# Performance work log

Measured on AMD Instinct MI355X. Metric: run time of the kernel, lower is better.

The kernel has to match this reference:

```python
"""Bidirectional hybrid encoder trunk: DEPTH layers of a Griffin-style parallel gated merge
of a multi-scale retention mixer (chunkwise-recurrent, bidirectional) and an S5 diagonal
state-space mixer (bidirectional associative scan), each followed by a SwiGLU FFN.
Pre-RMSNorm sub-layers, plain residual adds, final RMSNorm.

Inputs: x (BATCH, SEQ, D_MODEL) float32 plus per-layer parameters stacked on a leading
DEPTH axis. Output: (BATCH, SEQ, D_MODEL).
"""
import math
import jax
import jax.numpy as jnp
from jax import lax

D_MODEL = 2048
BATCH = 8
SEQ = 2048
DEPTH = 2

RET_HEADS = 4
RET_QK_DIM = 256
RET_V_DIM = D_MODEL // RET_HEADS
RET_QK_WIDTH = RET_HEADS * RET_QK_DIM
CHUNK = 128
ROPE_BASE = 10000.0
SSM_GROUP = 16
SSM_GROUPS = D_MODEL // SSM_GROUP
SSM_STATE = 64
DT_MIN = 0.001
DT_MAX = 0.1
D_FF = ((8 * D_MODEL // 3 + 255) // 256) * 256
IN_WIDTH = 2 * RET_QK_WIDTH + 5 * D_MODEL
EPS = 1e-6


def rms_norm(x, g):
    xf = x.astype(jnp.float32)
    y = xf * lax.rsqrt(jnp.mean(xf * xf, axis=-1, keepdims=True) + EPS)
    return (y * g.astype(jnp.float32)).astype(x.dtype)


def rotary(x):
    L = x.shape[1]
    half = x.shape[-1] // 2
    inv = 1.0 / (ROPE_BASE ** (jnp.arange(half, dtype=jnp.float32) / half))
    ang = jnp.arange(L, dtype=jnp.float32)[:, None] * inv[None, :]
    cos = jnp.cos(ang)[None, :, None, :]
    sin = jnp.sin(ang)[None, :, None, :]
    xf = x.astype(jnp.float32)
    x1, x2 = xf[..., :half], xf[..., half:]
    return jnp.concatenate([x1 * cos - x2 * sin, x1 * sin + x2 * cos], axis=-1)


def retention(q, k, v, log_gamma):
    """Bidirectional multi-scale retention, chunkwise-recurrent form.
    q,k: (B,L,H,dk) f32; v: (B,L,H,dv); log_gamma: (2,H) forward/backward log decays.
    y_n = sum_m D(n,m) (q_n . k_m) v_m with D = gamma_f^(n-m) for m<=n, gamma_b^(m-n) for m>n.
    """
    f32 = jnp.float32
    b, l, h, dk = q.shape
    dv = v.shape[-1]
    nc = l // CHUNK
    q = q.reshape(b, nc, CHUNK, h, dk)
    k = (k * dk ** -0.5).reshape(b, nc, CHUNK, h, dk)
    v = v.astype(f32).reshape(b, nc, CHUNK, h, dv)
    lg = log_gamma.astype(f32)
    lg_f, lg_b = lg[0], lg[1]
    t = jnp.arange(CHUNK, dtype=f32)
    diff = t[:, None] - t[None, :]
    dmat = jnp.exp(jnp.where(diff >= 0, lg_f[:, None, None] * diff, -lg_b[:, None, None] * diff))
    scores = jnp.einsum('bnthd,bnshd->bnhts', q, k) * dmat
    y = jnp.einsum('bnhts,bnshe->bnthe', scores, v)
    kf = k * jnp.exp(lg_f[None, :] * (CHUNK - 1.0 - t)[:, None])[:, :, None]
    kb = k * jnp.exp(lg_b[None, :] * t[:, None])[:, :, None]
    kv_f = jnp.einsum('bnshd,bnshe->nbhde', kf, v)
    kv_b = jnp.einsum('bnshd,bnshe->nbhde', kb, v)
    decay_f = jnp.exp(lg_f * CHUNK)[None, :, None, None]
    decay_b = jnp.exp(lg_b * CHUNK)[None, :, None, None]

    def step_f(s, kv):
        return decay_f * s + kv, s

    def step_b(s, kv):
        return decay_b * s + kv, s

    zero = jnp.zeros((b, h, dk, dv), f32)
    _, s_f = lax.scan(step_f, zero, kv_f)
    _, s_b = lax.scan(step_b, zero, kv_b, reverse=True)
    qf = q * jnp.exp(lg_f[None, :] * (t[:, None] + 1.0))[:, :, None]
    qb = q * jnp.exp(lg_b[None, :] * (CHUNK - t)[:, None])[:, :, None]
    y = y + jnp.einsum('bnthd,nbhde->bnthe', qf, s_f) + jnp.einsum('bnthd,nbhde->bnthe', qb, s_b)
    return y.reshape(b, l, h, dv)


def _linear_recurrence(e1, e2):
    a1, b1 = e1
    a2, b2 = e2
    return a1 * a2, a2 * b1 + b2


def s5_direction(u, a_re, a_im, log_dt, b_re, b_im, c_re, c_im, reverse):
    """One direction of the grouped MIMO S5 scan.
    u: (B,L,G,Hg) f32; a_*: (G,P); log_dt: (G,); b_*: (G,P,Hg); c_*: (G,Hg,P).
    Returns Re(C x_t): (B,L,G,Hg).
    """
    f32 = jnp.float32
    lam = lax.complex(a_re.astype(f32), a_im.astype(f32))
    dt = jnp.exp(log_dt.astype(f32))[:, None]
    lam_bar = jnp.exp(lam * dt)
    b_c = lax.complex(b_re.astype(f32), b_im.astype(f32))
    b_bar = ((lam_bar - 1.0) / lam)[:, :, None] * b_c
    bu = lax.complex(jnp.einsum('blgh,gph->blgp', u, jnp.real(b_bar)),
                     jnp.einsum('blgh,gph->blgp', u, jnp.imag(b_bar)))
    a = jnp.broadcast_to(lam_bar, bu.shape)
    _, xs = lax.associative_scan(_linear_recurrence, (a, bu), axis=1, reverse=reverse)
    return (jnp.einsum('blgp,ghp->blgh', jnp.real(xs), c_re.astype(f32))
            - jnp.einsum('blgp,ghp->blgh', jnp.imag(xs), c_im.astype(f32)))


def hybrid_mixer(h, w_in, log_gamma, a_re, a_im, log_dt, b_re, b_im, c_re, c_im,
                 d_skip, w_glu, b_glu, w_out):
    bsz, l, _ = h.shape
    dt_in = h.dtype
    proj = h @ w_in
    cuts = [RET_QK_WIDTH, 2 * RET_QK_WIDTH, 2 * RET_QK_WIDTH + D_MODEL,
            2 * RET_QK_WIDTH + 2 * D_MODEL, 2 * RET_QK_WIDTH + 3 * D_MODEL,
            2 * RET_QK_WIDTH + 4 * D_MODEL]
    q, k, v, g, u, gate_r, gate_s = jnp.split(proj, cuts, axis=-1)

    q = rotary(q.reshape(bsz, l, RET_HEADS, RET_QK_DIM))
    k = rotary(k.reshape(bsz, l, RET_HEADS, RET_QK_DIM))
    v = v.reshape(bsz, l, RET_HEADS, RET_V_DIM)
    y = retention(q, k, v, log_gamma)
    y = y * lax.rsqrt(jnp.mean(y * y, axis=-1, keepdims=True) + EPS)
    ret_out = jax.nn.silu(g.astype(jnp.float32)) * y.reshape(bsz, l, D_MODEL)

    uf = u.astype(jnp.float32)
    ug = uf.reshape(bsz, l, SSM_GROUPS, SSM_GROUP)
    ys = (s5_direction(ug, a_re[0], a_im[0], log_dt[0], b_re[0], b_im[0], c_re[0], c_im[0], False)
          + s5_direction(ug, a_re[1], a_im[1], log_dt[1], b_re[1], b_im[1], c_re[1], c_im[1], True))
    ys = ys.reshape(bsz, l, D_MODEL) + d_skip.astype(jnp.float32) * uf
    ys = jax.nn.gelu(ys).astype(dt_in)
    ssm_out = ys * jax.nn.sigmoid(ys @ w_glu + b_glu)

    merged = (jax.nn.sigmoid(gate_r) * ret_out.astype(dt_in)
              + jax.nn.sigmoid(gate_s) * ssm_out)
    return merged @ w_out


def swiglu(h, w_gate, w_up, w_down):
    return (jax.nn.silu(h @ w_gate) * (h @ w_up)) @ w_down


def setup_inputs(seed: int = 0) -> dict:
    key = jax.random.key(seed)
    ks = jax.random.split(key, 24)
    f32 = jnp.float32
    G, P, Hg = SSM_GROUPS, SSM_STATE, SSM_GROUP
    nrm = lambda k, shape, scale: jax.random.normal(k, shape, f32) * scale
    x = nrm(ks[0], (BATCH, SEQ, D_MODEL), 1.0)
    ln_mix_g = 1.0 + nrm(ks[1], (DEPTH, D_MODEL), 0.02)
    w_in = nrm(ks[2], (DEPTH, D_MODEL, IN_WIDTH), D_MODEL ** -0.5)
    base_lg = jnp.log(1.0 - 2.0 ** (-5.0 - jnp.arange(RET_HEADS, dtype=f32)))
    ret_log_gamma = base_lg[None, None, :] * (1.0 + nrm(ks[3], (DEPTH, 2, RET_HEADS), 0.05))
    n = jnp.arange(P, dtype=f32)
    ssm_a_re = -0.5 + nrm(ks[4], (DEPTH, 2, G, P), 0.01)
    ssm_a_im = math.pi * n[None, None, None, :] + nrm(ks[5], (DEPTH, 2, G, P), 0.01)
    ssm_log_dt = jax.random.uniform(ks[6], (DEPTH, 2, G), f32,
                                    math.log(DT_MIN), math.log(DT_MAX))
    ssm_b_re = nrm(ks[7], (DEPTH, 2, G, P, Hg), (2.0 * Hg) ** -0.5)
    ssm_b_im = nrm(ks[8], (DEPTH, 2, G, P, Hg), (2.0 * Hg) ** -0.5)
    ssm_c_re = nrm(ks[9], (DEPTH, 2, G, Hg, P), (2.0 * P) ** -0.5)
    ssm_c_im = nrm(ks[10], (DEPTH, 2, G, Hg, P), (2.0 * P) ** -0.5)
    ssm_d = nrm(ks[11], (DEPTH, D_MODEL), 1.0)
    w_glu = nrm(ks[12], (DEPTH, D_MODEL, D_MODEL), D_MODEL ** -0.5)
    b_glu = nrm(ks[13], (DEPTH, D_MODEL), 0.01)
    w_out = nrm(ks[14], (DEPTH, D_MODEL, D_MODEL), D_MODEL ** -0.5)
    ln_ffn_g = 1.0 + nrm(ks[15], (DEPTH, D_MODEL), 0.02)
    w_ffn_gate = nrm(ks[16], (DEPTH, D_MODEL, D_FF), D_MODEL ** -0.5)
    w_ffn_up = nrm(ks[17], (DEPTH, D_MODEL, D_FF), D_MODEL ** -0.5)
    w_ffn_down = nrm(ks[18], (DEPTH, D_FF, D_MODEL), D_FF ** -0.5)
    ln_final_g = 1.0 + nrm(ks[19], (D_MODEL,), 0.02)
    return {"x": x, "ln_mix_g": ln_mix_g, "w_in": w_in, "ret_log_gamma": ret_log_gamma,
            "ssm_a_re": ssm_a_re, "ssm_a_im": ssm_a_im, "ssm_log_dt": ssm_log_dt,
            "ssm_b_re": ssm_b_re, "ssm_b_im": ssm_b_im, "ssm_c_re": ssm_c_re,
            "ssm_c_im": ssm_c_im, "ssm_d": ssm_d, "w_glu": w_glu, "b_glu": b_glu,
            "w_out": w_out, "ln_ffn_g": ln_ffn_g, "w_ffn_gate": w_ffn_gate,
            "w_ffn_up": w_ffn_up, "w_ffn_down": w_ffn_down, "ln_final_g": ln_final_g}


def reference(x, ln_mix_g, w_in, ret_log_gamma, ssm_a_re, ssm_a_im, ssm_log_dt,
              ssm_b_re, ssm_b_im, ssm_c_re, ssm_c_im, ssm_d, w_glu, b_glu, w_out,
              ln_ffn_g, w_ffn_gate, w_ffn_up, w_ffn_down, ln_final_g):
    for i in range(DEPTH):
        h = rms_norm(x, ln_mix_g[i])
        x = x + hybrid_mixer(h, w_in[i], ret_log_gamma[i], ssm_a_re[i], ssm_a_im[i],
                             ssm_log_dt[i], ssm_b_re[i], ssm_b_im[i], ssm_c_re[i],
                             ssm_c_im[i], ssm_d[i], w_glu[i], b_glu[i], w_out[i])
        h = rms_norm(x, ln_ffn_g[i])
        x = x + swiglu(h, w_ffn_gate[i], w_ffn_up[i], w_ffn_down[i])
    return rms_norm(x, ln_final_g)
```

## Files before the change

kernel.hip:

```cpp
#include <hip/hip_runtime.h>
#include <hip/hip_cooperative_groups.h>
#include <cstdio>
namespace cg = cooperative_groups;

#ifndef PH_MASK
#define PH_MASK 0x7ff
#endif
#ifndef MULTI_LAUNCH
#define MULTI_LAUNCH 1
#endif

#define LAS __attribute__((address_space(3)))
typedef unsigned short bf16_t;
typedef short bf16x8 __attribute__((ext_vector_type(8)));
typedef float f32x4 __attribute__((ext_vector_type(4)));
typedef unsigned u32x4 __attribute__((ext_vector_type(4)));
typedef unsigned u32x2 __attribute__((ext_vector_type(2)));

constexpr int M_TOK = 16384, DM = 2048, SEQ = 2048, DFF = 5632;
constexpr float EPS = 1e-6f;
constexpr int BM = 256, BK = 64, HALF = 128, HTB = HALF * BK * 2, STAGE_BYTES = 8 * HTB, NXCD = 8, WGM = 8;
constexpr int LDS_BYTES = STAGE_BYTES;
constexpr int NPHASE = 21;

constexpr size_t MiB = 1048576;
constexpr size_t WS_WIN = 0, WS_WGLU = 48 * MiB, WS_WOUT = 56 * MiB, WS_ROPE = 64 * MiB, WS_YSQ = 66 * MiB;
constexpr size_t WS_Q = 67 * MiB, WS_K = 99 * MiB, WS_Y = WS_Q, WS_VT = 131 * MiB;
constexpr size_t WS_G = 195 * MiB, WS_U = 259 * MiB, WS_GR = 323 * MiB, WS_GS = 387 * MiB;
constexpr size_t WS_WGU = WS_G, WS_WD = WS_G + 44 * MiB;
constexpr size_t WS_P = 451 * MiB, WS_H = WS_P, WS_YPART = WS_P, WS_MERGED = WS_P, WS_HMID = WS_P + 64 * MiB;
constexpr size_t WS_END = 707 * MiB;
static_assert(WS_GR - WS_U == WS_U - WS_G && WS_GS - WS_GR == WS_U - WS_G, "G U GR GS spacing");

struct Params { const float* in[20]; float* out; unsigned char* ws; int ph_lo, ph_hi; };
typedef const __attribute__((address_space(4))) Params CParams;

__device__ __forceinline__ unsigned cvt_pk_bf16(float lo, float hi) { unsigned r; asm("v_cvt_pk_bf16_f32 %0, %1, %2" : "=v"(r) : "v"(lo), "v"(hi)); return r; }
__device__ __forceinline__ float bf_lo(unsigned u) { return __uint_as_float(u << 16); }
__device__ __forceinline__ float bf_hi(unsigned u) { return __uint_as_float(u & 0xffff0000u); }
__device__ __forceinline__ float fast_sigmoid(float x) { return __builtin_amdgcn_rcpf(1.0f + __builtin_amdgcn_exp2f(-1.44269504f * x)); }
__device__ __forceinline__ float wave_sum(float v) {
#pragma unroll
    for (int o = 1; o < 64; o <<= 1) v += __shfl_xor(v, o);
    return v;
}
__device__ __forceinline__ void sincos_acc(float th, float& s, float& c) {
    const double t = (double)th; const double k = rint(t * 0.15915494309189535); const double r = fma(-k, 6.283185307179586, t);
    const double r2 = r * r; double ts = r, ss = r, tc = 1.0, cs = 1.0;
#pragma unroll
    for (int n = 1; n <= 14; ++n) { ts *= -r2 * (1.0 / (double)((2 * n) * (2 * n + 1))); ss += ts; tc *= -r2 * (1.0 / (double)((2 * n - 1) * (2 * n))); cs += tc; }
    s = (float)ss; c = (float)cs;
}

__host__ __device__ __forceinline__ int lds_byte(int r, int c) { const int st = (r >> 4) * 2 + (c >> 5), rr = r & 15, cc = c & 31, ob = rr * 64 + cc * 2; return st * 1024 + (ob ^ (((ob >> 9) & 1) << 5)); }
__host__ __device__ __forceinline__ void stage_rc(int b, int& R, int& C) { const int st = b / 1024, sb = b % 1024, swz = sb ^ (((sb >> 9) & 1) << 5); R = (st >> 1) * 16 + swz / 64; C = (st & 1) * 32 + (swz % 64) / 2; }
__host__ __device__ __forceinline__ int perm32(int rho) { const int n = rho >> 4, i = rho & 15; return 8 * (i >> 2) + 4 * n + (i & 3); }

struct GemmD {
    const bf16_t* A; const bf16_t* Bt;
    int lda, ldb, K, nM, nN, nZ, zdiv, pad;
    long long sA1, sA2, sB1, sB2;
};
__device__ __forceinline__ bool unit_at(const GemmD& g, int G, int c, int i, int& pm, int& pn, int& z) {
    const long long L = (long long)i * G + c; const int per = g.nM * g.nN; if (L >= (long long)per * g.nZ) return false;
    z = (int)(L / per); int wgid = (int)(L % per);
    { const int q = per / NXCD, r = per % NXCD, xcd = wgid % NXCD, off = wgid / NXCD; wgid = (xcd < r ? xcd * (q + 1) : r * (q + 1) + (xcd - r) * q) + off; }
    const int nig = WGM * g.nN, gid = wgid / nig, fm = gid * WGM, gsz = (g.nM - fm) < WGM ? (g.nM - fm) : WGM;
    pm = fm + ((wgid % nig) % gsz); pn = (wgid % nig) / gsz; return true;
}

template <class Epi>
__device__ __forceinline__ void gemm_phase(LAS unsigned char* lds, const GemmD g, const Epi& E, int G, int c) {
    int tid_ = threadIdx.x; asm volatile("" : "+v"(tid_));
    const int tid = tid_, wid = __builtin_amdgcn_readfirstlane(tid >> 6), lane = tid & 63, wr = wid >> 2, wc = wid & 3, fr = lane & 15, fq = lane >> 4;
    const int K = g.K, nt = K / BK;
    unsigned voffA[2], voffB[2];
#pragma unroll
    for (int i = 0; i < 2; ++i) { int R, C; stage_rc(tid * 16 + i * 8192, R, C); const int Rb = Epi::PERM ? ((R & ~31) + perm32(R & 31)) : R;
        voffA[i] = (unsigned)(R * g.lda + C) * 2u; voffB[i] = (unsigned)(Rb * g.ldb + C) * 2u; }
    const size_t kstep = (size_t)(BK * 2);
    const size_t hstepA = (size_t)HALF * g.lda * 2, hstepB = (size_t)HALF * g.ldb * 2;
    const unsigned ldsw = (unsigned)wid * 1024u;
    const int aoff = lds_byte(wr * 64 + fr, fq * 8), boff = lds_byte(wc * 32 + fr, fq * 8);
#define PG8_SA(b, h) (((b) * 2 + (h)) * HTB)
#define PG8_SB(b, h) ((4 + (b) * 2 + (h)) * HTB)
#define PG8_STAGE(bufoff, gbase, voff) do { _Pragma("unroll") for (int _i = 0; _i < 2; ++_i) \
        __builtin_amdgcn_global_load_lds((const unsigned*)((const char*)(gbase) + (voff)[_i]), (LAS unsigned*)(lds + (bufoff) + ldsw + _i * 8192), 16, 0, 0); } while (0)
#define PG8_LDA(dst, b, h) do { _Pragma("unroll") for (int m = 0; m < 4; ++m) _Pragma("unroll") for (int k = 0; k < 2; ++k) dst[m][k] = *(const LAS bf16x8*)(lds + PG8_SA(b, h) + aoff + m * 2048 + k * 1024); } while (0)
#define PG8_LDB(dst, b, h) do { _Pragma("unroll") for (int n = 0; n < 2; ++n) _Pragma("unroll") for (int k = 0; k < 2; ++k) dst[n][k] = *(const LAS bf16x8*)(lds + PG8_SB(b, h) + boff + n * 2048 + k * 1024); } while (0)
#define PG8_MMA(ai, bj, At, Bt) do { __builtin_amdgcn_s_setprio(1); _Pragma("unroll") for (int m = 0; m < 4; ++m) _Pragma("unroll") for (int n = 0; n < 2; ++n) _Pragma("unroll") for (int k = 0; k < 2; ++k) \
        acc[ai][bj][m][n] = __builtin_amdgcn_mfma_f32_16x16x32_bf16(Bt[n][k], At[m][k], acc[ai][bj][m][n], 0, 0, 0); __builtin_amdgcn_s_setprio(0); } while (0)
#define PG8_WAIT_V(n) asm volatile("s_waitcnt vmcnt(" #n ")" ::: "memory")
#define PG8_WAIT_L(n) asm volatile("s_waitcnt lgkmcnt(" #n ")" ::: "memory")
#define PG8_BAR __builtin_amdgcn_s_barrier()
#define PG8_SCHED __builtin_amdgcn_sched_barrier(0)
#define PG8_APTR(z_, pm_) ((const char*)g.A + 2 * ((size_t)((z_) / g.zdiv) * (size_t)g.sA1 + (size_t)((z_) % g.zdiv) * (size_t)g.sA2 + (size_t)(pm_) * BM * g.lda))
#define PG8_BPTR(z_, pn_) ((const char*)g.Bt + 2 * ((size_t)((z_) / g.zdiv) * (size_t)g.sB1 + (size_t)((z_) % g.zdiv) * (size_t)g.sB2 + (size_t)(pn_) * BM * g.ldb))
    int cpm, cpn, cz, npm = 0, npn = 0, nz = 0, ui = 0;
    if (!unit_at(g, G, c, 0, cpm, cpn, cz)) return;
    f32x4 acc[2][2][4][2];
#pragma unroll
    for (int a = 0; a < 2; ++a)
#pragma unroll
        for (int b = 0; b < 2; ++b)
#pragma unroll
            for (int m = 0; m < 4; ++m)
#pragma unroll
                for (int n = 0; n < 2; ++n) acc[a][b][m][n] = (f32x4){0.f, 0.f, 0.f, 0.f};
    bf16x8 At[4][2], B0[2][2], B1[2][2];
    const char* cA = PG8_APTR(cz, cpm); const char* cB = PG8_BPTR(cz, cpn);
    PG8_STAGE(PG8_SB(0, 0), cB, voffB); PG8_STAGE(PG8_SA(0, 0), cA, voffA); PG8_STAGE(PG8_SB(0, 1), cB + hstepB, voffB); PG8_STAGE(PG8_SA(0, 1), cA + hstepA, voffA);
    if (wr == 1) PG8_BAR;
    PG8_WAIT_V(4); PG8_BAR;
    PG8_STAGE(PG8_SB(1, 0), cB + kstep, voffB); PG8_STAGE(PG8_SA(1, 0), cA + kstep, voffA); PG8_STAGE(PG8_SB(1, 1), cB + hstepB + kstep, voffB);
    PG8_WAIT_V(6); PG8_BAR;
    for (;;) {
        const bool has_next = unit_at(g, G, c, ui + 1, npm, npn, nz);
        const char* nA = has_next ? PG8_APTR(nz, npm) : cA; const char* nB = has_next ? PG8_BPTR(nz, npn) : cB;
        for (int t = 0; t < nt; t += 2) {
            const bool last = (t == nt - 2);
            const char* a1 = cA + (size_t)(t + 1) * kstep;
            const char* a2 = last ? nA : cA + (size_t)(t + 2) * kstep; const char* b2 = last ? nB : cB + (size_t)(t + 2) * kstep;
            const char* a3 = a2 + kstep; const char* b3 = b2 + kstep;
            PG8_LDB(B0, 0, 0); PG8_SCHED; PG8_LDA(At, 0, 0); PG8_STAGE(PG8_SA(1, 1), a1 + hstepA, voffA);
            PG8_WAIT_L(8); PG8_BAR; PG8_WAIT_L(0); PG8_MMA(0, 0, At, B0); PG8_BAR; PG8_SCHED;
            PG8_LDB(B1, 0, 1); PG8_STAGE(PG8_SB(0, 0), b2, voffB);
            PG8_BAR; PG8_WAIT_L(0); PG8_MMA(0, 1, At, B1); PG8_BAR;
            PG8_LDA(At, 0, 1); PG8_STAGE(PG8_SA(0, 0), a2, voffA);
            PG8_BAR; PG8_WAIT_L(0); PG8_MMA(1, 0, At, B0); PG8_BAR; PG8_SCHED;
            PG8_STAGE(PG8_SB(0, 1), b2 + hstepB, voffB);
            PG8_WAIT_V(6); PG8_BAR; PG8_MMA(1, 1, At, B1); PG8_BAR;
            PG8_LDB(B0, 1, 0); PG8_SCHED; PG8_LDA(At, 1, 0); PG8_STAGE(PG8_SA(0, 1), a2 + hstepA, voffA);
            PG8_WAIT_L(8); PG8_BAR; PG8_WAIT_L(0); PG8_MMA(0, 0, At, B0); PG8_BAR; PG8_SCHED;
            PG8_LDB(B1, 1, 1); PG8_STAGE(PG8_SB(1, 0), b3, voffB);
            PG8_BAR; PG8_WAIT_L(0); PG8_MMA(0, 1, At, B1); PG8_BAR;
            PG8_LDA(At, 1, 1); PG8_STAGE(PG8_SA(1, 0), a3, voffA);
            PG8_BAR; PG8_WAIT_L(0); PG8_MMA(1, 0, At, B0); PG8_BAR; PG8_SCHED;
            PG8_STAGE(PG8_SB(1, 1), b3 + hstepB, voffB);
            PG8_WAIT_V(6); PG8_BAR; PG8_MMA(1, 1, At, B1); PG8_BAR;
        }
        E(acc, cpm, cpn, cz, wr, wc, fr, fq);
        if (!has_next) break;
#pragma unroll
        for (int a = 0; a < 2; ++a)
#pragma unroll
            for (int b = 0; b < 2; ++b)
#pragma unroll
                for (int m = 0; m < 4; ++m)
#pragma unroll
                    for (int n = 0; n < 2; ++n) acc[a][b][m][n] = (f32x4){0.f, 0.f, 0.f, 0.f};
        cpm = npm; cpn = npn; cz = nz; cA = nA; cB = nB; ++ui;
    }
    PG8_WAIT_V(0);
    if (wr == 0) PG8_BAR;
    PG8_BAR;
#undef PG8_SA
#undef PG8_SB
#undef PG8_STAGE
#undef PG8_LDA
#undef PG8_LDB
#undef PG8_MMA
#undef PG8_WAIT_V
#undef PG8_WAIT_L
#undef PG8_BAR
#undef PG8_SCHED
#undef PG8_APTR
#undef PG8_BPTR
}

typedef const f32x4 (&AccRef)[2][2][4][2];

__device__ __forceinline__ u32x4 pack8(f32x4 v0, f32x4 v1) { u32x4 w; w.x = cvt_pk_bf16(v0[0], v0[1]); w.y = cvt_pk_bf16(v0[2], v0[3]); w.z = cvt_pk_bf16(v1[0], v1[1]); w.w = cvt_pk_bf16(v1[2], v1[3]); return w; }

struct EpiIn {
    static constexpr bool PERM = true;
    bf16_t *Q, *G; const float* rc; const float* rs;
    __device__ __forceinline__ void operator()(AccRef acc, int pm, int pn, int z, int wr, int wc, int fr, int fq) const {
        const int row0 = pm * BM + wr * 64 + fr, cw = wc * 32 + 8 * fq;
        if (pn < 8) {
            bf16_t* base = Q + (size_t)(pn >= 4 ? 1 : 0) * ((WS_K - WS_Q) / 2); const int head = pn & 3; const float sc = (pn >= 4) ? 0.0625f : 1.0f;
#pragma unroll
            for (int ai = 0; ai < 2; ++ai)
#pragma unroll
                for (int m = 0; m < 4; ++m) {
                    const int row = row0 + ai * HALF + m * 16, pos = row & (SEQ - 1);
                    const float* cp = rc + pos * 128 + cw; const float* sp = rs + pos * 128 + cw;
                    f32x4 o1[2], o2[2];
#pragma unroll
                    for (int n = 0; n < 2; ++n) { const f32x4 cv = *(const f32x4*)(cp + 4 * n), sv = *(const f32x4*)(sp + 4 * n); const f32x4 x1 = acc[ai][0][m][n], x2 = acc[ai][1][m][n];
                        o1[n] = (x1 * cv - x2 * sv) * sc; o2[n] = (x1 * sv + x2 * cv) * sc; }
                    bf16_t* rowp = base + (size_t)row * 1024 + head * 256 + cw;
                    *(u32x4*)rowp = pack8(o1[0], o1[1]); *(u32x4*)(rowp + 128) = pack8(o2[0], o2[1]);
                    asm volatile("" ::: "memory");
                }
        } else {
            const int t = (pn - 8) >> 3, ct = (pn - 8) & 7;
            bf16_t* base = G + (size_t)t * ((WS_U - WS_G) / 2);
#pragma unroll
            for (int ai = 0; ai < 2; ++ai)
#pragma unroll
                for (int m = 0; m < 4; ++m) {
                    bf16_t* rowp = base + (size_t)(row0 + ai * HALF + m * 16) * DM + ct * 256 + cw;
#pragma unroll
                    for (int bj = 0; bj < 2; ++bj) { f32x4 v0 = acc[ai][bj][m][0], v1 = acc[ai][bj][m][1];
                        if (t != 1) {
#pragma unroll
                            for (int j = 0; j < 4; ++j) { const float s0 = fast_sigmoid(v0[j]), s1 = fast_sigmoid(v1[j]); v0[j] = (t == 0) ? v0[j] * s0 : s0; v1[j] = (t == 0) ? v1[j] * s1 : s1; } }
                        *(u32x4*)(rowp + bj * HALF) = pack8(v0, v1); }
                }
        }
    }
};
struct EpiBf16 {
    static constexpr bool PERM = true;
    bf16_t* C; int ldc;
    __device__ __forceinline__ void operator()(AccRef acc, int pm, int pn, int z, int wr, int wc, int fr, int fq) const {
        const int row0 = pm * BM + wr * 64 + fr, col0 = pn * BM + wc * 32 + 8 * fq;
#pragma unroll
        for (int ai = 0; ai < 2; ++ai)
#pragma unroll
            for (int m = 0; m < 4; ++m) { bf16_t* rowp = C + (size_t)(row0 + ai * HALF + m * 16) * ldc + col0;
#pragma unroll
                for (int bj = 0; bj < 2; ++bj) *(u32x4*)(rowp + bj * HALF) = pack8(acc[ai][bj][m][0], acc[ai][bj][m][1]); }
    }
};
struct EpiS {
    static constexpr bool PERM = true;
    bf16_t* P; const float* lg;
    __device__ __forceinline__ void operator()(AccRef acc, int pm, int pn, int z, int wr, int wc, int fr, int fq) const {
        const int h = z & 3; const float lf2 = lg[h] * 1.44269504f, lb2 = lg[4 + h] * 1.44269504f;
        const int row0 = pm * BM + wr * 64 + fr, col0 = pn * BM + wc * 32 + 8 * fq;
        bf16_t* Pz = P + (size_t)z * SEQ * SEQ;
#pragma unroll
        for (int ai = 0; ai < 2; ++ai)
#pragma unroll
            for (int m = 0; m < 4; ++m) { const int row = row0 + ai * HALF + m * 16; bf16_t* rowp = Pz + (size_t)row * SEQ + col0;
#pragma unroll
                for (int bj = 0; bj < 2; ++bj) { f32x4 v[2];
#pragma unroll
                    for (int n = 0; n < 2; ++n)
#pragma unroll
                        for (int j = 0; j < 4; ++j) { const int d = row - (col0 + bj * HALF + 4 * n + j); const float l2 = d >= 0 ? lf2 : lb2; const float ad = (float)(d >= 0 ? d : -d);
                            v[n][j] = acc[ai][bj][m][n][j] * __builtin_amdgcn_exp2f(l2 * ad); }
                    *(u32x4*)(rowp + bj * HALF) = pack8(v[0], v[1]); } }
    }
};
struct EpiPV {
    static constexpr bool PERM = true;
    bf16_t* Y; float* ysq;
    __device__ __forceinline__ void operator()(AccRef acc, int pm, int pn, int z, int wr, int wc, int fr, int fq) const {
        const int b = z >> 2, h = z & 3;
        const int row0 = b * SEQ + pm * BM + wr * 64 + fr, col0 = h * 512 + pn * BM + wc * 32 + 8 * fq;
#pragma unroll
        for (int ai = 0; ai < 2; ++ai)
#pragma unroll
            for (int m = 0; m < 4; ++m) { const int row = row0 + ai * HALF + m * 16; bf16_t* rowp = Y + (size_t)row * DM + col0; float s = 0.f;
#pragma unroll
                for (int bj = 0; bj < 2; ++bj) { const f32x4 v0 = acc[ai][bj][m][0], v1 = acc[ai][bj][m][1];
                    s += (v0[0] * v0[0] + v0[1] * v0[1]) + (v0[2] * v0[2] + v0[3] * v0[3]) + (v1[0] * v1[0] + v1[1] * v1[1]) + (v1[2] * v1[2] + v1[3] * v1[3]);
                    *(u32x4*)(rowp + bj * HALF) = pack8(v0, v1); }
                s += __shfl_xor(s, 16); s += __shfl_xor(s, 32);
                if (fq == 0) atomicAdd(ysq + (size_t)row * 4 + h, s); }
    }
};
struct EpiGlu {
    static constexpr bool PERM = true;
    const bf16_t *YS, *Y, *G, *GR, *GS; const float* ysq; const float* bglu; bf16_t* O;
    __device__ __forceinline__ void operator()(AccRef acc, int pm, int pn, int z, int wr, int wc, int fr, int fq) const {
        const int row0 = pm * BM + wr * 64 + fr, col0 = pn * BM + wc * 32 + 8 * fq, h = pn >> 1;
#pragma unroll
        for (int ai = 0; ai < 2; ++ai)
#pragma unroll
            for (int m = 0; m < 4; ++m) { const int row = row0 + ai * HALF + m * 16; const float rsn = 1.0f / sqrtf(ysq[(size_t)row * 4 + h] * (1.0f / 512.0f) + EPS);
#pragma unroll
                for (int bj = 0; bj < 2; ++bj) { const size_t off = (size_t)row * DM + col0 + bj * HALF;
                    const u32x4 ys = *(const u32x4*)(YS + off), yy = *(const u32x4*)(Y + off), gg = *(const u32x4*)(G + off), gr = *(const u32x4*)(GR + off), gs = *(const u32x4*)(GS + off);
                    const f32x4 b0 = *(const f32x4*)(bglu + col0 + bj * HALF), b1 = *(const f32x4*)(bglu + col0 + bj * HALF + 4);
                    f32x4 o0, o1;
#pragma unroll
                    for (int q = 0; q < 4; ++q) { const float a = (q < 2) ? acc[ai][bj][m][0][2 * q] + b0[2 * q] : acc[ai][bj][m][1][2 * q - 4] + b1[2 * q - 4];
                        const float a2 = (q < 2) ? acc[ai][bj][m][0][2 * q + 1] + b0[2 * q + 1] : acc[ai][bj][m][1][2 * q - 3] + b1[2 * q - 3];
                        const float r0 = bf_lo(gr[q]) * bf_lo(gg[q]) * bf_lo(yy[q]) * rsn + bf_lo(gs[q]) * bf_lo(ys[q]) * fast_sigmoid(a);
                        const float r1 = bf_hi(gr[q]) * bf_hi(gg[q]) * bf_hi(yy[q]) * rsn + bf_hi(gs[q]) * bf_hi(ys[q]) * fast_sigmoid(a2);
                        if (q < 2) { o0[2 * q] = r0; o0[2 * q + 1] = r1; } else { o1[2 * q - 4] = r0; o1[2 * q - 3] = r1; } }
                    *(u32x4*)(O + off) = pack8(o0, o1); asm volatile("" ::: "memory"); } }
    }
};
struct EpiRes {
    static constexpr bool PERM = false;
    const float* xin; float* out;
    __device__ __forceinline__ void operator()(AccRef acc, int pm, int pn, int z, int wr, int wc, int fr, int fq) const {
        const int row0 = pm * BM + wr * 64 + fr, col0 = pn * BM + wc * 32 + 4 * fq;
#pragma unroll
        for (int ai = 0; ai < 2; ++ai)
#pragma unroll
            for (int m = 0; m < 4; ++m) { const size_t off = (size_t)(row0 + ai * HALF + m * 16) * DM + col0;
#pragma unroll
                for (int bj = 0; bj < 2; ++bj)
#pragma unroll
                    for (int n = 0; n < 2; ++n) { const f32x4 xv = *(const f32x4*)(xin + off + bj * HALF + n * 16); *(f32x4*)(out + off + bj * HALF + n * 16) = xv + acc[ai][bj][m][n]; }
                asm volatile("" ::: "memory"); }
    }
};
struct EpiFfnUp {
    static constexpr bool PERM = true;
    bf16_t* Hm;
    __device__ __forceinline__ void operator()(AccRef acc, int pm, int pn, int z, int wr, int wc, int fr, int fq) const {
        const int row0 = pm * BM + wr * 64 + fr, col0 = pn * HALF + wc * 32 + 8 * fq;
#pragma unroll
        for (int ai = 0; ai < 2; ++ai)
#pragma unroll
            for (int m = 0; m < 4; ++m) { f32x4 v[2];
#pragma unroll
                for (int n = 0; n < 2; ++n)
#pragma unroll
                    for (int j = 0; j < 4; ++j) { const float gt = acc[ai][0][m][n][j]; v[n][j] = gt * fast_sigmoid(gt) * acc[ai][1][m][n][j]; }
                *(u32x4*)(Hm + (size_t)(row0 + ai * HALF + m * 16) * DFF + col0) = pack8(v[0], v[1]); }
    }
};

__device__ __forceinline__ void transpose_item(const float* W, int ldw, int srccol0, bf16_t* WT, int K, int dstrow0, int k0, LAS float* scr, int lane) {
#pragma unroll 8
    for (int i = 0; i < 32; ++i) { const int kk = 2 * i + (lane >> 5); scr[kk * 33 + (lane & 31)] = W[(size_t)(k0 + kk) * ldw + srccol0 + (lane & 31)]; }
    asm volatile("s_waitcnt lgkmcnt(0)" ::: "memory");
    const int c = lane & 7;
#pragma unroll
    for (int j = 0; j < 4; ++j) { const int n = (lane >> 3) + 8 * j; const LAS float* s = scr + (8 * c) * 33 + n;
        u32x4 o; o.x = cvt_pk_bf16(s[0 * 33], s[1 * 33]); o.y = cvt_pk_bf16(s[2 * 33], s[3 * 33]); o.z = cvt_pk_bf16(s[4 * 33], s[5 * 33]); o.w = cvt_pk_bf16(s[6 * 33], s[7 * 33]);
        *(u32x4*)(WT + (size_t)(dstrow0 + n) * K + k0 + 8 * c) = o; }
    asm volatile("s_waitcnt lgkmcnt(0)" ::: "memory");
}
__device__ __forceinline__ void norm_rows_bf16(const float* x, const float* g, bf16_t* out, int gw, int NGW, int lane) {
    for (int m = gw; m < M_TOK; m += NGW) {
        const f32x4* xr = (const f32x4*)(x + (size_t)m * DM) + lane; f32x4 v[8]; float s = 0.f;
#pragma unroll
        for (int j = 0; j < 8; ++j) { v[j] = xr[64 * j]; s += (v[j][0] * v[j][0] + v[j][1] * v[j][1]) + (v[j][2] * v[j][2] + v[j][3] * v[j][3]); }
        const float r = 1.0f / sqrtf(wave_sum(s) * (1.0f / DM) + EPS);
        u32x2* o = (u32x2*)(out + (size_t)m * DM) + lane;
#pragma unroll
        for (int j = 0; j < 8; ++j) { const f32x4 gv = ((const f32x4*)g)[64 * j + lane]; u32x2 w; w.x = cvt_pk_bf16(v[j][0] * r * gv[0], v[j][1] * r * gv[1]); w.y = cvt_pk_bf16(v[j][2] * r * gv[2], v[j][3] * r * gv[3]); o[64 * j] = w; }
    }
}
__device__ __forceinline__ void norm_rows_f32(const float* x, const float* g, float* out, int gw, int NGW, int lane) {
    for (int m = gw; m < M_TOK; m += NGW) {
        const f32x4* xr = (const f32x4*)(x + (size_t)m * DM) + lane; f32x4 v[8]; float s = 0.f;
#pragma unroll
        for (int j = 0; j < 8; ++j) { v[j] = xr[64 * j]; s += (v[j][0] * v[j][0] + v[j][1] * v[j][1]) + (v[j][2] * v[j][2] + v[j][3] * v[j][3]); }
        const float r = 1.0f / sqrtf(wave_sum(s) * (1.0f / DM) + EPS);
        f32x4* o = (f32x4*)(out + (size_t)m * DM) + lane;
#pragma unroll
        for (int j = 0; j < 8; ++j) { const f32x4 gv = ((const f32x4*)g)[64 * j + lane]; o[64 * j] = v[j] * r * gv; }
    }
}

constexpr int S5_BU_PITCH = 132;
constexpr int S5_XS_PITCH = 136;
constexpr int S5_WAVE_BYTES = 16 * S5_BU_PITCH * 4 + 16 * S5_XS_PITCH * 2;
__device__ __forceinline__ void s5_phase(LAS unsigned char* lds, CParams* pp, int layer, int G, int c) {
    int tid_ = threadIdx.x; asm volatile("" : "+v"(tid_));
    const int tid = tid_, wid = __builtin_amdgcn_readfirstlane(tid >> 6), lane = tid & 63;
    const int gl = wid & 3, dir = wid >> 2;
    LAS float* bu = (LAS float*)(lds + wid * S5_WAVE_BYTES);
    LAS bf16_t* xs = (LAS bf16_t*)(lds + wid * S5_WAVE_BYTES + 16 * S5_BU_PITCH * 4);
    bf16_t* U = (bf16_t*)(pp->ws + WS_U); float* YP = (float*)(pp->ws + WS_YPART);
    const int l15 = lane & 15, lq = lane >> 4;
    for (int task = c; task < 256; task += G) {
        const int b = task >> 5, g = (task & 31) * 4 + gl;
        const size_t pg = ((size_t)(layer * 2 + dir) * 128 + g);
        const float are = pp->in[4][pg * 64 + lane], aim = pp->in[5][pg * 64 + lane];
        const float dt = expf(pp->in[6][pg]);
        float sn, cs; sincos_acc(aim * dt, sn, cs);
        const float mag = expf(are * dt); const float lbr = mag * cs, lbi = mag * sn;
        const float den = 1.0f / (are * are + aim * aim); const float xr_ = lbr - 1.0f, xi_ = lbi;
        const float cfr = (xr_ * are + xi_ * aim) * den, cfi = (xi_ * are - xr_ * aim) * den;
        bf16x8 Bf[8];
#pragma unroll
        for (int cb = 0; cb < 8; ++cb) { const int pb = cb * 8 + (l15 >> 1), part = lane & 1; const float cr = __shfl(cfr, pb), ci = __shfl(cfi, pb);
            bf16x8 f = (bf16x8){0, 0, 0, 0, 0, 0, 0, 0};
            if (lq < 2) { const float* br = pp->in[7] + (pg * 64 + pb) * 16 + lq * 8; const float* bi = pp->in[8] + (pg * 64 + pb) * 16 + lq * 8;
                const f32x4 br0 = *(const f32x4*)br, br1 = *(const f32x4*)(br + 4), bi0 = *(const f32x4*)bi, bi1 = *(const f32x4*)(bi + 4);
                float vv[8];
#pragma unroll
                for (int j = 0; j < 8; ++j) { const float bre = j < 4 ? br0[j & 3] : br1[j & 3], bim = j < 4 ? bi0[j & 3] : bi1[j & 3]; vv[j] = part ? (cr * bim + ci * bre) : (cr * bre - ci * bim); }
                const unsigned w0 = cvt_pk_bf16(vv[0], vv[1]), w1 = cvt_pk_bf16(vv[2], vv[3]), w2 = cvt_pk_bf16(vv[4], vv[5]), w3 = cvt_pk_bf16(vv[6], vv[7]);
                f[0] = (short)(w0 & 0xffff); f[1] = (short)(w0 >> 16); f[2] = (short)(w1 & 0xffff); f[3] = (short)(w1 >> 16); f[4] = (short)(w2 & 0xffff); f[5] = (short)(w2 >> 16); f[6] = (short)(w3 & 0xffff); f[7] = (short)(w3 >> 16); }
            Bf[cb] = f; }
        bf16x8 Cf[4];
#pragma unroll
        for (int kb = 0; kb < 4; ++kb) { const int pc = kb * 16 + lq * 4; const f32x4 cr = *(const f32x4*)(pp->in[9] + (pg * 16 + l15) * 64 + pc), ci = *(const f32x4*)(pp->in[10] + (pg * 16 + l15) * 64 + pc);
            const unsigned w0 = cvt_pk_bf16(cr[0], -ci[0]), w1 = cvt_pk_bf16(cr[1], -ci[1]), w2 = cvt_pk_bf16(cr[2], -ci[2]), w3 = cvt_pk_bf16(cr[3], -ci[3]);
            bf16x8 f; f[0] = (short)(w0 & 0xffff); f[1] = (short)(w0 >> 16); f[2] = (short)(w1 & 0xffff); f[3] = (short)(w1 >> 16); f[4] = (short)(w2 & 0xffff); f[5] = (short)(w2 >> 16); f[6] = (short)(w3 & 0xffff); f[7] = (short)(w3 >> 16);
            Cf[kb] = f; }
        const float dsk = pp->in[11][layer * DM + g * 16 + l15];
        float xr = 0.f, xi = 0.f;
        for (int k = 0; k < 128; ++k) {
            if (k == 64) { __threadfence(); __syncthreads(); __threadfence(); }
            const int ch = dir ? 127 - k : k;
            const size_t tok0 = (size_t)b * SEQ + ch * 16;
            bf16x8 Af = (bf16x8){0, 0, 0, 0, 0, 0, 0, 0};
            if (lq < 2) Af = *(const bf16x8*)(U + (tok0 + l15) * DM + g * 16 + lq * 8);
            float uo[4];
#pragma unroll
            for (int r = 0; r < 4; ++r) uo[r] = __uint_as_float(((unsigned)U[(tok0 + 4 * lq + r) * DM + g * 16 + l15]) << 16);
#pragma unroll
            for (int cb = 0; cb < 8; ++cb) { f32x4 d = __builtin_amdgcn_mfma_f32_16x16x32_bf16(Af, Bf[cb], (f32x4){0.f, 0.f, 0.f, 0.f}, 0, 0, 0);
#pragma unroll
                for (int r = 0; r < 4; ++r) bu[(4 * lq + r) * S5_BU_PITCH + cb * 16 + l15] = d[r]; }
            asm volatile("s_waitcnt lgkmcnt(0)" ::: "memory");
#pragma unroll
            for (int s = 0; s < 16; ++s) { const int t = dir ? 15 - s : s;
                const float br = bu[t * S5_BU_PITCH + 2 * lane], bi = bu[t * S5_BU_PITCH + 2 * lane + 1];
                const float nr = lbr * xr - lbi * xi + br, ni = lbr * xi + lbi * xr + bi; xr = nr; xi = ni;
                *(LAS unsigned*)(xs + t * S5_XS_PITCH + 2 * lane) = cvt_pk_bf16(xr, xi); }
            asm volatile("s_waitcnt lgkmcnt(0)" ::: "memory");
            f32x4 y = (f32x4){0.f, 0.f, 0.f, 0.f};
#pragma unroll
            for (int kb = 0; kb < 4; ++kb) { const bf16x8 xa = *(const LAS bf16x8*)(xs + l15 * S5_XS_PITCH + kb * 32 + lq * 8); y = __builtin_amdgcn_mfma_f32_16x16x32_bf16(xa, Cf[kb], y, 0, 0, 0); }
            asm volatile("s_waitcnt lgkmcnt(0)" ::: "memory");
            if (k < 64) {
#pragma unroll
                for (int r = 0; r < 4; ++r) YP[(tok0 + 4 * lq + r) * DM + g * 16 + l15] = y[r];
            } else {
#pragma unroll
                for (int r = 0; r < 4; ++r) { const size_t o = (tok0 + 4 * lq + r) * DM + g * 16 + l15; const float tot = y[r] + YP[o] + dsk * uo[r];
                    const float zz = 0.7978845608f * (tot + 0.044715f * tot * tot * tot); const float ge = tot * fast_sigmoid(2.0f * zz);
                    U[o] = (bf16_t)(cvt_pk_bf16(ge, 0.f) & 0xffff); }
            }
        }
        __syncthreads();
    }
}

__global__ void __launch_bounds__(512, 2) mega_fwd(Params p_) {
    extern __shared__ __attribute__((aligned(16))) unsigned char lds_raw[];
    LAS unsigned char* lds = (LAS unsigned char*)lds_raw;
    cg::grid_group grid = cg::this_grid();
    const int ph_lo = p_.ph_lo, ph_hi = p_.ph_hi;
    for (int ph = ph_lo; ph < ph_hi; ++ph) {
        if (ph > ph_lo) grid.sync();
        CParams* pp = (CParams*)__builtin_amdgcn_kernarg_segment_ptr(); asm volatile("" : "+s"(pp));
        int tid_ = threadIdx.x; asm volatile("" : "+v"(tid_));
        const int tid = tid_, wave = __builtin_amdgcn_readfirstlane(tid >> 6), lane = tid & 63;
        const int G = gridDim.x, c = blockIdx.x, gw = c * 8 + wave, NGW = G * 8;
        unsigned char* ws = pp->ws; float* outp = pp->out;
        bf16_t* WinT = (bf16_t*)(ws + WS_WIN); bf16_t* WgluT = (bf16_t*)(ws + WS_WGLU); bf16_t* WoutT = (bf16_t*)(ws + WS_WOUT);
        bf16_t* WguT = (bf16_t*)(ws + WS_WGU); bf16_t* WdT = (bf16_t*)(ws + WS_WD);
        float* ropec = (float*)(ws + WS_ROPE); float* ropes = ropec + SEQ * 128; float* ysq = (float*)(ws + WS_YSQ);
        bf16_t* Qb = (bf16_t*)(ws + WS_Q); bf16_t* Kb = (bf16_t*)(ws + WS_K); bf16_t* Yb = (bf16_t*)(ws + WS_Y); bf16_t* Vt = (bf16_t*)(ws + WS_VT);
        bf16_t* Gb = (bf16_t*)(ws + WS_G); bf16_t* Ub = (bf16_t*)(ws + WS_U); bf16_t* GRb = (bf16_t*)(ws + WS_GR); bf16_t* GSb = (bf16_t*)(ws + WS_GS);
        bf16_t* Pb = (bf16_t*)(ws + WS_P); bf16_t* Hb = (bf16_t*)(ws + WS_H); bf16_t* Mg = (bf16_t*)(ws + WS_MERGED); bf16_t* Hm = (bf16_t*)(ws + WS_HMID);
        LAS float* scr = (LAS float*)(lds + wave * 16384);
        const int layer = ph / 10, sub = ph % 10;
        if (ph == 20) { if ((PH_MASK >> 10) & 1) norm_rows_f32(outp, pp->in[19], outp, gw, NGW, lane); continue; }
        const float* xcur = (layer == 0) ? pp->in[0] : outp;
        switch (sub) {
        case 0: if (!((PH_MASK >> 0) & 1)) break; {
            const float* win = pp->in[2] + (size_t)layer * DM * 12288; const float* wglu = pp->in[12] + (size_t)layer * DM * DM; const float* wout = pp->in[14] + (size_t)layer * DM * DM;
            constexpr int I_IN = 32 * 384, I_SQ = 32 * 64;
            for (int it = gw; it < I_IN + 2 * I_SQ; it += NGW) {
                int r = it;
                if (r < I_IN) { const int kb = r / 384, nb = r % 384; const int sb = nb < 64 ? nb : (nb < 320 ? nb + 64 : nb - 256); transpose_item(win, 12288, sb * 32, WinT, DM, nb * 32, kb * 64, scr, lane); continue; }
                r -= I_IN;
                if (r < I_SQ) { const int kb = r / 64, nb = r % 64; transpose_item(wglu, DM, nb * 32, WgluT, DM, nb * 32, kb * 64, scr, lane); continue; }
                r -= I_SQ;
                { const int kb = r / 64, nb = r % 64; transpose_item(wout, DM, nb * 32, WoutT, DM, nb * 32, kb * 64, scr, lane); }
            }
            if (layer == 0) {
                for (int e = c * 512 + tid; e < SEQ * 128; e += G * 512) { const int pos = e >> 7, i = e & 127;
                    const float inv = 1.0f / (float)exp((double)i * (1.0 / 128.0) * 9.210340371976184); float sn, cs; sincos_acc((float)pos * inv, sn, cs); ropec[e] = cs; ropes[e] = sn; }
            }
            for (int e = c * 512 + tid; e < M_TOK * 4; e += G * 512) ysq[e] = 0.f;
            norm_rows_bf16(xcur, pp->in[1] + layer * DM, Hb, gw, NGW, lane);
            __syncthreads();
        } break;
        case 1: if (!((PH_MASK >> 1) & 1)) break; {
            { GemmD g{}; g.A = Hb; g.Bt = WinT; g.lda = DM; g.ldb = DM; g.K = DM; g.nM = 64; g.nN = 40; g.nZ = 1; g.zdiv = 1;
              EpiIn E{Qb, Gb, ropec, ropes}; gemm_phase(lds, g, E, G, c); }
            { GemmD g{}; g.A = WinT + (size_t)10240 * DM; g.Bt = Hb; g.lda = DM; g.ldb = DM; g.K = DM; g.nM = 8; g.nN = 64; g.nZ = 1; g.zdiv = 1;
              EpiBf16 E{Vt, M_TOK}; gemm_phase(lds, g, E, G, c); }
        } break;
        case 2: if (!((PH_MASK >> 2) & 1)) break; s5_phase(lds, pp, layer, G, c); break;
        case 3: if (!((PH_MASK >> 3) & 1)) break; {
            GemmD g{}; g.A = Qb; g.Bt = Kb; g.lda = 1024; g.ldb = 1024; g.K = 256; g.nM = 8; g.nN = 8; g.nZ = 32; g.zdiv = 4;
            g.sA1 = (long long)SEQ * 1024; g.sA2 = 256; g.sB1 = (long long)SEQ * 1024; g.sB2 = 256;
            EpiS E{Pb, pp->in[3] + layer * 8}; gemm_phase(lds, g, E, G, c);
        } break;
        case 4: if (!((PH_MASK >> 4) & 1)) break; {
            GemmD g{}; g.A = Pb; g.Bt = Vt; g.lda = SEQ; g.ldb = M_TOK; g.K = SEQ; g.nM = 8; g.nN = 2; g.nZ = 32; g.zdiv = 4;
            g.sA1 = (long long)4 * SEQ * SEQ; g.sA2 = (long long)SEQ * SEQ; g.sB1 = SEQ; g.sB2 = (long long)512 * M_TOK;
            EpiPV E{Yb, ysq}; gemm_phase(lds, g, E, G, c);
        } break;
        case 5: if (!((PH_MASK >> 5) & 1)) break; {
            GemmD g{}; g.A = Ub; g.Bt = WgluT; g.lda = DM; g.ldb = DM; g.K = DM; g.nM = 64; g.nN = 8; g.nZ = 1; g.zdiv = 1;
            EpiGlu E{Ub, Yb, Gb, GRb, GSb, ysq, pp->in[13] + layer * DM, Mg}; gemm_phase(lds, g, E, G, c);
        } break;
        case 6: if (!((PH_MASK >> 6) & 1)) break; {
            GemmD g{}; g.A = Mg; g.Bt = WoutT; g.lda = DM; g.ldb = DM; g.K = DM; g.nM = 64; g.nN = 8; g.nZ = 1; g.zdiv = 1;
            EpiRes E{xcur, outp}; gemm_phase(lds, g, E, G, c);
        } break;
        case 7: if (!((PH_MASK >> 7) & 1)) break; {
            const float* wg = pp->in[16] + (size_t)layer * DM * DFF; const float* wu = pp->in[17] + (size_t)layer * DM * DFF; const float* wd = pp->in[18] + (size_t)layer * DFF * DM;
            constexpr int I_GU = 32 * 352, I_D = 88 * 64;
            for (int it = gw; it < I_GU + I_D; it += NGW) {
                int r = it;
                if (r < I_GU) { const int kb = r / 352, nb = r % 352; const int tile = nb >> 3, w = nb & 7; transpose_item(w < 4 ? wg : wu, DFF, (tile * 4 + (w & 3)) * 32, WguT, DM, nb * 32, kb * 64, scr, lane); continue; }
                r -= I_GU;
                { const int kb = r / 64, nb = r % 64; transpose_item(wd, DM, nb * 32, WdT, DFF, nb * 32, kb * 64, scr, lane); }
            }
            norm_rows_bf16(outp, pp->in[15] + layer * DM, Hb, gw, NGW, lane);
            __syncthreads();
        } break;
        case 8: if (!((PH_MASK >> 8) & 1)) break; {
            GemmD g{}; g.A = Hb; g.Bt = WguT; g.lda = DM; g.ldb = DM; g.K = DM; g.nM = 64; g.nN = 44; g.nZ = 1; g.zdiv = 1;
            EpiFfnUp E{Hm}; gemm_phase(lds, g, E, G, c);
        } break;
        case 9: if (!((PH_MASK >> 9) & 1)) break; {
            GemmD g{}; g.A = Hm; g.Bt = WdT; g.lda = DFF; g.ldb = DFF; g.K = DFF; g.nM = 64; g.nN = 8; g.nZ = 1; g.zdiv = 1;
            EpiRes E{outp, outp}; gemm_phase(lds, g, E, G, c);
        } break;
        }
    }
}

extern "C" void kernel_launch(void* const* d_in, const int* in_sizes, int n_in, void* d_out, int out_size, void* d_ws, size_t ws_size, hipStream_t stream) {
    static int grid = 0;
    if (grid == 0) {
        if (n_in != 20 || out_size != M_TOK * DM || ws_size < WS_END) { fprintf(stderr, "kernel_launch: unexpected shapes (n_in %d, out %d, ws %zu < %zu)\n", n_in, out_size, ws_size, (size_t)WS_END); grid = -1; return; }
        int dev = 0, cus = 0, per_cu = 0;
        hipGetDevice(&dev); hipDeviceGetAttribute(&cus, hipDeviceAttributeMultiprocessorCount, dev);
        if (hipFuncSetAttribute((const void*)mega_fwd, hipFuncAttributeMaxDynamicSharedMemorySize, LDS_BYTES) != hipSuccess) { fprintf(stderr, "kernel_launch: hipFuncSetAttribute failed\n"); grid = -1; return; }
        if (hipOccupancyMaxActiveBlocksPerMultiprocessor(&per_cu, (const void*)mega_fwd, 512, LDS_BYTES) != hipSuccess || per_cu < 1) { fprintf(stderr, "kernel_launch: occupancy query says %d\n", per_cu); per_cu = 1; }
        (void)hipGetLastError();
        grid = cus * 1;
        if (grid <= 0) grid = 256;
    }
    if (grid < 0) return;
    Params p{};
    for (int i = 0; i < 20; ++i) p.in[i] = (const float*)d_in[i];
    p.out = (float*)d_out; p.ws = (unsigned char*)d_ws;
#if MULTI_LAUNCH
    for (int ph = 0; ph < NPHASE; ++ph) { p.ph_lo = ph; p.ph_hi = ph + 1; hipLaunchKernelGGL(mega_fwd, dim3(grid), dim3(512), LDS_BYTES, stream, p); }
#else
    p.ph_lo = 0; p.ph_hi = NPHASE;
    void* args[] = {&p};
    hipError_t e = hipLaunchCooperativeKernel((const void*)mega_fwd, dim3(grid), dim3(512), args, LDS_BYTES, stream);
    if (e != hipSuccess) fprintf(stderr, "kernel_launch: cooperative launch failed: %s (grid %d)\n", hipGetErrorString(e), grid);
#endif
}
```

Before: 6.270 ms.

## Fold RMSNorm into GEMM epilogues, fuse phases, switch to single cooperative launch

Result: faster. 5.234 ms (-16.5%).

```diff
diff --git a/kernel.hip b/kernel.hip
--- a/kernel.hip
+++ b/kernel.hip
@@ -3,12 +3,6 @@
 #include <cstdio>
 namespace cg = cooperative_groups;
 
-#ifndef PH_MASK
-#define PH_MASK 0x7ff
-#endif
-#ifndef MULTI_LAUNCH
-#define MULTI_LAUNCH 1
-#endif
 
 #define LAS __attribute__((address_space(3)))
 typedef unsigned short bf16_t;
@@ -19,9 +13,11 @@
 
 constexpr int M_TOK = 16384, DM = 2048, SEQ = 2048, DFF = 5632;
 constexpr float EPS = 1e-6f;
-constexpr int BM = 256, BK = 64, HALF = 128, HTB = HALF * BK * 2, STAGE_BYTES = 8 * HTB, NXCD = 8, WGM = 8;
-constexpr int LDS_BYTES = STAGE_BYTES;
-constexpr int NPHASE = 21;
+constexpr int BM = 256, BK = 64, HALF = 128, HTB = HALF * BK * 2, STAGE_BYTES = 8 * HTB, NXCD = 8, WGM = 4;
+constexpr int RED_OFF = STAGE_BYTES + 16;
+constexpr int LDS_BYTES = RED_OFF + 4096;
+constexpr int PER_LAYER = 9;
+constexpr int NPHASE = 2 * PER_LAYER;
 
 constexpr size_t MiB = 1048576;
 constexpr size_t WS_WIN = 0, WS_WGLU = 48 * MiB, WS_WOUT = 56 * MiB, WS_ROPE = 64 * MiB, WS_YSQ = 66 * MiB;
@@ -29,13 +25,19 @@
 constexpr size_t WS_G = 195 * MiB, WS_U = 259 * MiB, WS_GR = 323 * MiB, WS_GS = 387 * MiB;
 constexpr size_t WS_WGU = WS_G, WS_WD = WS_G + 44 * MiB;
 constexpr size_t WS_P = 451 * MiB, WS_H = WS_P, WS_YPART = WS_P, WS_MERGED = WS_P, WS_HMID = WS_P + 64 * MiB;
+constexpr size_t WS_YS = WS_GR;
+constexpr size_t WS_RSA = 66 * MiB + 256 * 1024, WS_RSB = 66 * MiB + 320 * 1024;
+constexpr size_t WS_XBM = WS_P, WS_XBF = WS_Q;
+constexpr size_t WS_BAR = 66 * MiB + 512 * 1024;
 constexpr size_t WS_END = 707 * MiB;
 static_assert(WS_GR - WS_U == WS_U - WS_G && WS_GS - WS_GR == WS_U - WS_G, "G U GR GS spacing");
 
 struct Params { const float* in[20]; float* out; unsigned char* ws; int ph_lo, ph_hi; };
 typedef const __attribute__((address_space(4))) Params CParams;
 
-__device__ __forceinline__ unsigned cvt_pk_bf16(float lo, float hi) { unsigned r; asm("v_cvt_pk_bf16_f32 %0, %1, %2" : "=v"(r) : "v"(lo), "v"(hi)); return r; }
+typedef __bf16 bf16x2_t __attribute__((ext_vector_type(2)));
+typedef float f32x2_t __attribute__((ext_vector_type(2)));
+__device__ __forceinline__ unsigned cvt_pk_bf16(float lo, float hi) { f32x2_t v = {lo, hi}; bf16x2_t b = __builtin_convertvector(v, bf16x2_t); return __builtin_bit_cast(unsigned, b); }
 __device__ __forceinline__ float bf_lo(unsigned u) { return __uint_as_float(u << 16); }
 __device__ __forceinline__ float bf_hi(unsigned u) { return __uint_as_float(u & 0xffff0000u); }
 __device__ __forceinline__ float fast_sigmoid(float x) { return __builtin_amdgcn_rcpf(1.0f + __builtin_amdgcn_exp2f(-1.44269504f * x)); }
@@ -58,12 +60,13 @@
 
 struct GemmD {
     const bf16_t* A; const bf16_t* Bt;
-    int lda, ldb, K, nM, nN, nZ, zdiv, pad;
+    int lda, ldb, K, nM, nN, nZ, zdiv, rev;
     long long sA1, sA2, sB1, sB2;
 };
 __device__ __forceinline__ bool unit_at(const GemmD& g, int G, int c, int i, int& pm, int& pn, int& z) {
-    const long long L = (long long)i * G + c; const int per = g.nM * g.nN; if (L >= (long long)per * g.nZ) return false;
-    z = (int)(L / per); int wgid = (int)(L % per);
+    int L = i * G + c; const int per = g.nM * g.nN; if (L >= per * g.nZ) return false;
+    if (g.rev) L = per * g.nZ - 1 - L;
+    z = L / per; int wgid = L % per;
     { const int q = per / NXCD, r = per % NXCD, xcd = wgid % NXCD, off = wgid / NXCD; wgid = (xcd < r ? xcd * (q + 1) : r * (q + 1) + (xcd - r) * q) + off; }
     const int nig = WGM * g.nN, gid = wgid / nig, fm = gid * WGM, gsz = (g.nM - fm) < WGM ? (g.nM - fm) : WGM;
     pm = fm + ((wgid % nig) % gsz); pn = (wgid % nig) / gsz; return true;
@@ -99,6 +102,10 @@
     int cpm, cpn, cz, npm = 0, npn = 0, nz = 0, ui = 0;
     if (!unit_at(g, G, c, 0, cpm, cpn, cz)) return;
     f32x4 acc[2][2][4][2];
+#define PG8_PIN_ACC() do { _Pragma("unroll") for (int a = 0; a < 2; ++a) _Pragma("unroll") for (int b = 0; b < 2; ++b) _Pragma("unroll") for (int m = 0; m < 4; ++m) \
+        asm volatile("" : "+v"(acc[a][b][m][0]), "+v"(acc[a][b][m][1])); } while (0)
+    if constexpr (Epi::PRELOAD) E.preload(acc, cpm, cpn, cz, wr, wc, fr, fq);
+    else {
 #pragma unroll
     for (int a = 0; a < 2; ++a)
 #pragma unroll
@@ -107,13 +114,15 @@
             for (int m = 0; m < 4; ++m)
 #pragma unroll
                 for (int n = 0; n < 2; ++n) acc[a][b][m][n] = (f32x4){0.f, 0.f, 0.f, 0.f};
+    }
     bf16x8 At[4][2], B0[2][2], B1[2][2];
     const char* cA = PG8_APTR(cz, cpm); const char* cB = PG8_BPTR(cz, cpn);
-    PG8_STAGE(PG8_SB(0, 0), cB, voffB); PG8_STAGE(PG8_SA(0, 0), cA, voffA); PG8_STAGE(PG8_SB(0, 1), cB + hstepB, voffB); PG8_STAGE(PG8_SA(0, 1), cA + hstepA, voffA);
+    PG8_STAGE(PG8_SB(0, 0), cB, voffB); PG8_STAGE(PG8_SB(0, 1), cB + hstepB, voffB); PG8_STAGE(PG8_SA(0, 0), cA, voffA); PG8_STAGE(PG8_SA(0, 1), cA + hstepA, voffA);
     if (wr == 1) PG8_BAR;
-    PG8_WAIT_V(4); PG8_BAR;
+    PG8_WAIT_V(2); PG8_BAR;
     PG8_STAGE(PG8_SB(1, 0), cB + kstep, voffB); PG8_STAGE(PG8_SA(1, 0), cA + kstep, voffA); PG8_STAGE(PG8_SB(1, 1), cB + hstepB + kstep, voffB);
     PG8_WAIT_V(6); PG8_BAR;
+    if constexpr (Epi::PRELOAD) PG8_PIN_ACC();
     for (;;) {
         const bool has_next = unit_at(g, G, c, ui + 1, npm, npn, nz);
         const char* nA = has_next ? PG8_APTR(nz, npm) : cA; const char* nB = has_next ? PG8_BPTR(nz, npn) : cB;
@@ -122,25 +131,20 @@
             const char* a1 = cA + (size_t)(t + 1) * kstep;
             const char* a2 = last ? nA : cA + (size_t)(t + 2) * kstep; const char* b2 = last ? nB : cB + (size_t)(t + 2) * kstep;
             const char* a3 = a2 + kstep; const char* b3 = b2 + kstep;
-            PG8_LDB(B0, 0, 0); PG8_SCHED; PG8_LDA(At, 0, 0); PG8_STAGE(PG8_SA(1, 1), a1 + hstepA, voffA);
-            PG8_WAIT_L(8); PG8_BAR; PG8_WAIT_L(0); PG8_MMA(0, 0, At, B0); PG8_BAR; PG8_SCHED;
-            PG8_LDB(B1, 0, 1); PG8_STAGE(PG8_SB(0, 0), b2, voffB);
-            PG8_BAR; PG8_WAIT_L(0); PG8_MMA(0, 1, At, B1); PG8_BAR;
-            PG8_LDA(At, 0, 1); PG8_STAGE(PG8_SA(0, 0), a2, voffA);
-            PG8_BAR; PG8_WAIT_L(0); PG8_MMA(1, 0, At, B0); PG8_BAR; PG8_SCHED;
-            PG8_STAGE(PG8_SB(0, 1), b2 + hstepB, voffB);
-            PG8_WAIT_V(6); PG8_BAR; PG8_MMA(1, 1, At, B1); PG8_BAR;
-            PG8_LDB(B0, 1, 0); PG8_SCHED; PG8_LDA(At, 1, 0); PG8_STAGE(PG8_SA(0, 1), a2 + hstepA, voffA);
-            PG8_WAIT_L(8); PG8_BAR; PG8_WAIT_L(0); PG8_MMA(0, 0, At, B0); PG8_BAR; PG8_SCHED;
-            PG8_LDB(B1, 1, 1); PG8_STAGE(PG8_SB(1, 0), b3, voffB);
-            PG8_BAR; PG8_WAIT_L(0); PG8_MMA(0, 1, At, B1); PG8_BAR;
-            PG8_LDA(At, 1, 1); PG8_STAGE(PG8_SA(1, 0), a3, voffA);
-            PG8_BAR; PG8_WAIT_L(0); PG8_MMA(1, 0, At, B0); PG8_BAR; PG8_SCHED;
-            PG8_STAGE(PG8_SB(1, 1), b3 + hstepB, voffB);
-            PG8_WAIT_V(6); PG8_BAR; PG8_MMA(1, 1, At, B1); PG8_BAR;
+            PG8_LDB(B0, 0, 0); PG8_LDB(B1, 0, 1); PG8_SCHED; PG8_LDA(At, 0, 0); PG8_STAGE(PG8_SA(1, 1), a1 + hstepA, voffA);
+            PG8_WAIT_V(8); PG8_WAIT_L(0); PG8_BAR; PG8_MMA(0, 0, At, B0); PG8_MMA(0, 1, At, B1); PG8_BAR; PG8_SCHED;
+            PG8_LDA(At, 0, 1); PG8_STAGE(PG8_SB(0, 0), b2, voffB); PG8_STAGE(PG8_SB(0, 1), b2 + hstepB, voffB); PG8_STAGE(PG8_SA(0, 0), a2, voffA);
+            PG8_WAIT_V(8); PG8_WAIT_L(0); PG8_BAR; PG8_MMA(1, 0, At, B0); PG8_MMA(1, 1, At, B1); PG8_BAR; PG8_SCHED;
+            PG8_LDB(B0, 1, 0); PG8_LDB(B1, 1, 1); PG8_SCHED; PG8_LDA(At, 1, 0); PG8_STAGE(PG8_SA(0, 1), a2 + hstepA, voffA);
+            PG8_WAIT_V(8); PG8_WAIT_L(0); PG8_BAR; PG8_MMA(0, 0, At, B0); PG8_MMA(0, 1, At, B1); PG8_BAR; PG8_SCHED;
+            PG8_LDA(At, 1, 1); PG8_STAGE(PG8_SB(1, 0), b3, voffB); PG8_STAGE(PG8_SB(1, 1), b3 + hstepB, voffB); PG8_STAGE(PG8_SA(1, 0), a3, voffA);
+            PG8_WAIT_V(8); PG8_WAIT_L(0); PG8_BAR; PG8_MMA(1, 0, At, B0); PG8_MMA(1, 1, At, B1); PG8_BAR; PG8_SCHED;
         }
+        if (wr == 0) PG8_BAR;
         E(acc, cpm, cpn, cz, wr, wc, fr, fq);
         if (!has_next) break;
+        if constexpr (Epi::PRELOAD) { E.preload(acc, npm, npn, nz, wr, wc, fr, fq); PG8_PIN_ACC(); }
+        else {
 #pragma unroll
         for (int a = 0; a < 2; ++a)
 #pragma unroll
@@ -149,11 +153,13 @@
                 for (int m = 0; m < 4; ++m)
 #pragma unroll
                     for (int n = 0; n < 2; ++n) acc[a][b][m][n] = (f32x4){0.f, 0.f, 0.f, 0.f};
+        }
         cpm = npm; cpn = npn; cz = nz; cA = nA; cB = nB; ++ui;
+        if (wr == 1) PG8_BAR;
     }
     PG8_WAIT_V(0);
-    if (wr == 0) PG8_BAR;
     PG8_BAR;
+#undef PG8_PIN_ACC
 #undef PG8_SA
 #undef PG8_SB
 #undef PG8_STAGE
@@ -173,84 +179,145 @@
 __device__ __forceinline__ u32x4 pack8(f32x4 v0, f32x4 v1) { u32x4 w; w.x = cvt_pk_bf16(v0[0], v0[1]); w.y = cvt_pk_bf16(v0[2], v0[3]); w.z = cvt_pk_bf16(v1[0], v1[1]); w.w = cvt_pk_bf16(v1[2], v1[3]); return w; }
 
 struct EpiIn {
-    static constexpr bool PERM = true;
-    bf16_t *Q, *G; const float* rc; const float* rs;
+    static constexpr bool PERM = true, PRELOAD = false;
+    bf16_t *Q, *G; const float* rc; const float* rs; const float* rsq;
     __device__ __forceinline__ void operator()(AccRef acc, int pm, int pn, int z, int wr, int wc, int fr, int fq) const {
         const int row0 = pm * BM + wr * 64 + fr, cw = wc * 32 + 8 * fq;
+        float rrow[2][4];
+#pragma unroll
+        for (int ai = 0; ai < 2; ++ai)
+#pragma unroll
+            for (int m = 0; m < 4; ++m) rrow[ai][m] = rsq[row0 + ai * HALF + m * 16];
+#pragma unroll
+        for (int ai = 0; ai < 2; ++ai)
+#pragma unroll
+            for (int m = 0; m < 4; ++m) rrow[ai][m] = 1.0f / sqrtf(rrow[ai][m] * (1.0f / DM) + EPS);
         if (pn < 8) {
             bf16_t* base = Q + (size_t)(pn >= 4 ? 1 : 0) * ((WS_K - WS_Q) / 2); const int head = pn & 3; const float sc = (pn >= 4) ? 0.0625f : 1.0f;
+            f32x4 tb[2][4];
+#define ROPE_LOAD(slot, it) do { const int pos_ = (row0 + ((it) >> 2) * HALF + ((it) & 3) * 16) & (SEQ - 1); const float* cp_ = rc + pos_ * 128 + cw; const float* sp_ = rs + pos_ * 128 + cw; \
+            tb[slot][0] = *(const f32x4*)cp_; tb[slot][1] = *(const f32x4*)(cp_ + 4); tb[slot][2] = *(const f32x4*)sp_; tb[slot][3] = *(const f32x4*)(sp_ + 4); } while (0)
+            ROPE_LOAD(0, 0);
+#pragma unroll
+            for (int it = 0; it < 8; ++it) {
+                if (it + 1 < 8) ROPE_LOAD((it + 1) & 1, it + 1);
+                asm volatile("" ::: "memory");
+                const int ai = it >> 2, m = it & 3, sl = it & 1; const int row = row0 + ai * HALF + m * 16; const float scr_ = sc * rrow[ai][m];
+                f32x4 o1[2], o2[2];
+#pragma unroll
+                for (int n = 0; n < 2; ++n) { const f32x4 cv = tb[sl][n], sv = tb[sl][2 + n]; const f32x4 x1 = acc[ai][0][m][n], x2 = acc[ai][1][m][n];
+                    o1[n] = (x1 * cv - x2 * sv) * scr_; o2[n] = (x1 * sv + x2 * cv) * scr_; }
+                bf16_t* rowp = base + (size_t)row * 1024 + head * 256 + cw;
+                *(u32x4*)rowp = pack8(o1[0], o1[1]); *(u32x4*)(rowp + 128) = pack8(o2[0], o2[1]);
+            }
+#undef ROPE_LOAD
+        } else if (pn < 24) {
+            const int c0 = (pn - 8) * HALF + cw;
 #pragma unroll
             for (int ai = 0; ai < 2; ++ai)
 #pragma unroll
+                for (int m = 0; m < 4; ++m) { const int row = row0 + ai * HALF + m * 16; const float rr = rrow[ai][m]; f32x4 v[2];
+#pragma unroll
+                    for (int n = 0; n < 2; ++n)
+#pragma unroll
+                        for (int j = 0; j < 4; ++j) { const float gv = acc[ai][0][m][n][j] * rr, gr = acc[ai][1][m][n][j] * rr; v[n][j] = gv * __builtin_amdgcn_rcpf((1.0f + __builtin_amdgcn_exp2f(-1.44269504f * gv)) * (1.0f + __builtin_amdgcn_exp2f(-1.44269504f * gr))); }
+                    *(u32x4*)(G + (size_t)row * DM + c0) = pack8(v[0], v[1]); }
+        } else {
+            const int t = (pn - 24) >> 3, ct = (pn - 24) & 7;
+            bf16_t* base = G + (size_t)(t == 0 ? 1 : 3) * ((WS_U - WS_G) / 2);
+#pragma unroll
+            for (int ai = 0; ai < 2; ++ai)
+#pragma unroll
                 for (int m = 0; m < 4; ++m) {
-                    const int row = row0 + ai * HALF + m * 16, pos = row & (SEQ - 1);
-                    const float* cp = rc + pos * 128 + cw; const float* sp = rs + pos * 128 + cw;
-                    f32x4 o1[2], o2[2];
-#pragma unroll
-                    for (int n = 0; n < 2; ++n) { const f32x4 cv = *(const f32x4*)(cp + 4 * n), sv = *(const f32x4*)(sp + 4 * n); const f32x4 x1 = acc[ai][0][m][n], x2 = acc[ai][1][m][n];
-                        o1[n] = (x1 * cv - x2 * sv) * sc; o2[n] = (x1 * sv + x2 * cv) * sc; }
-                    bf16_t* rowp = base + (size_t)row * 1024 + head * 256 + cw;
-                    *(u32x4*)rowp = pack8(o1[0], o1[1]); *(u32x4*)(rowp + 128) = pack8(o2[0], o2[1]);
-                    asm volatile("" ::: "memory");
-                }
-        } else {
-            const int t = (pn - 8) >> 3, ct = (pn - 8) & 7;
-            bf16_t* base = G + (size_t)t * ((WS_U - WS_G) / 2);
-#pragma unroll
-            for (int ai = 0; ai < 2; ++ai)
-#pragma unroll
-                for (int m = 0; m < 4; ++m) {
-                    bf16_t* rowp = base + (size_t)(row0 + ai * HALF + m * 16) * DM + ct * 256 + cw;
-#pragma unroll
-                    for (int bj = 0; bj < 2; ++bj) { f32x4 v0 = acc[ai][bj][m][0], v1 = acc[ai][bj][m][1];
-                        if (t != 1) {
-#pragma unroll
-                            for (int j = 0; j < 4; ++j) { const float s0 = fast_sigmoid(v0[j]), s1 = fast_sigmoid(v1[j]); v0[j] = (t == 0) ? v0[j] * s0 : s0; v1[j] = (t == 0) ? v1[j] * s1 : s1; } }
+                    const int row = row0 + ai * HALF + m * 16; const float rr = rrow[ai][m];
+                    bf16_t* rowp = base + (size_t)row * DM + ct * 256 + cw;
+#pragma unroll
+                    for (int bj = 0; bj < 2; ++bj) { f32x4 v0 = acc[ai][bj][m][0] * rr, v1 = acc[ai][bj][m][1] * rr;
+                        if (t == 1) {
+#pragma unroll
+                            for (int j = 0; j < 4; ++j) { v0[j] = fast_sigmoid(v0[j]); v1[j] = fast_sigmoid(v1[j]); } }
                         *(u32x4*)(rowp + bj * HALF) = pack8(v0, v1); }
                 }
         }
     }
 };
 struct EpiBf16 {
-    static constexpr bool PERM = true;
-    bf16_t* C; int ldc;
+    static constexpr bool PERM = true, PRELOAD = false;
+    bf16_t* C; int ldc; const float* rsq;
     __device__ __forceinline__ void operator()(AccRef acc, int pm, int pn, int z, int wr, int wc, int fr, int fq) const {
         const int row0 = pm * BM + wr * 64 + fr, col0 = pn * BM + wc * 32 + 8 * fq;
+        f32x4 cs[2][2];
+#pragma unroll
+        for (int bj = 0; bj < 2; ++bj)
+#pragma unroll
+            for (int n = 0; n < 2; ++n) { const f32x4 q = *(const f32x4*)(rsq + col0 + bj * HALF + 4 * n);
+#pragma unroll
+                for (int j = 0; j < 4; ++j) cs[bj][n][j] = 1.0f / sqrtf(q[j] * (1.0f / DM) + EPS); }
 #pragma unroll
         for (int ai = 0; ai < 2; ++ai)
 #pragma unroll
             for (int m = 0; m < 4; ++m) { bf16_t* rowp = C + (size_t)(row0 + ai * HALF + m * 16) * ldc + col0;
 #pragma unroll
-                for (int bj = 0; bj < 2; ++bj) *(u32x4*)(rowp + bj * HALF) = pack8(acc[ai][bj][m][0], acc[ai][bj][m][1]); }
+                for (int bj = 0; bj < 2; ++bj) *(u32x4*)(rowp + bj * HALF) = pack8(acc[ai][bj][m][0] * cs[bj][0], acc[ai][bj][m][1] * cs[bj][1]); }
     }
 };
 struct EpiS {
-    static constexpr bool PERM = true;
+    static constexpr bool PERM = true, PRELOAD = false;
     bf16_t* P; const float* lg;
     __device__ __forceinline__ void operator()(AccRef acc, int pm, int pn, int z, int wr, int wc, int fr, int fq) const {
         const int h = z & 3; const float lf2 = lg[h] * 1.44269504f, lb2 = lg[4 + h] * 1.44269504f;
         const int row0 = pm * BM + wr * 64 + fr, col0 = pn * BM + wc * 32 + 8 * fq;
         bf16_t* Pz = P + (size_t)z * SEQ * SEQ;
-#pragma unroll
-        for (int ai = 0; ai < 2; ++ai)
-#pragma unroll
-            for (int m = 0; m < 4; ++m) { const int row = row0 + ai * HALF + m * 16; bf16_t* rowp = Pz + (size_t)row * SEQ + col0;
-#pragma unroll
-                for (int bj = 0; bj < 2; ++bj) { f32x4 v[2];
-#pragma unroll
-                    for (int n = 0; n < 2; ++n)
-#pragma unroll
-                        for (int j = 0; j < 4; ++j) { const int d = row - (col0 + bj * HALF + 4 * n + j); const float l2 = d >= 0 ? lf2 : lb2; const float ad = (float)(d >= 0 ? d : -d);
-                            v[n][j] = acc[ai][bj][m][n][j] * __builtin_amdgcn_exp2f(l2 * ad); }
-                    *(u32x4*)(rowp + bj * HALF) = pack8(v[0], v[1]); } }
+        if (pm == pn) {
+#pragma unroll
+            for (int ai = 0; ai < 2; ++ai)
+#pragma unroll
+                for (int m = 0; m < 4; ++m) { const int row = row0 + ai * HALF + m * 16; bf16_t* rowp = Pz + (size_t)row * SEQ + col0;
+#pragma unroll
+                    for (int bj = 0; bj < 2; ++bj) { f32x4 v[2];
+#pragma unroll
+                        for (int n = 0; n < 2; ++n)
+#pragma unroll
+                            for (int j = 0; j < 4; ++j) { const int d = row - (col0 + bj * HALF + 4 * n + j); const float l2 = d >= 0 ? lf2 : lb2; const float ad = (float)(d >= 0 ? d : -d);
+                                v[n][j] = acc[ai][bj][m][n][j] * __builtin_amdgcn_exp2f(l2 * ad); }
+                        *(u32x4*)(rowp + bj * HALF) = pack8(v[0], v[1]); } }
+        } else {
+            const bool fwd = pm > pn; const float l2 = fwd ? lf2 : lb2; const int piv = (fwd ? pm : pn) * BM;
+            f32x4 cf[2][2];
+#pragma unroll
+            for (int bj = 0; bj < 2; ++bj)
+#pragma unroll
+                for (int n = 0; n < 2; ++n)
+#pragma unroll
+                    for (int j = 0; j < 4; ++j) { const int col = col0 + bj * HALF + 4 * n + j; cf[bj][n][j] = __builtin_amdgcn_exp2f(l2 * (float)(fwd ? piv - col : col - piv)); }
+#pragma unroll
+            for (int ai = 0; ai < 2; ++ai)
+#pragma unroll
+                for (int m = 0; m < 4; ++m) { const int row = row0 + ai * HALF + m * 16; bf16_t* rowp = Pz + (size_t)row * SEQ + col0;
+                    const float rf = __builtin_amdgcn_exp2f(l2 * (float)(fwd ? row - piv : piv - row));
+#pragma unroll
+                    for (int bj = 0; bj < 2; ++bj) *(u32x4*)(rowp + bj * HALF) = pack8(acc[ai][bj][m][0] * (cf[bj][0] * rf), acc[ai][bj][m][1] * (cf[bj][1] * rf)); }
+        }
     }
 };
+__device__ __forceinline__ void publish_row_sums(LAS float* red, const float (&sq)[2][4], int wr, int wc, int fr, int fq, float* dst, int dst_stride) {
+    if (fq == 0) {
+#pragma unroll
+        for (int ai = 0; ai < 2; ++ai)
+#pragma unroll
+            for (int m = 0; m < 4; ++m) red[(ai * HALF + wr * 64 + m * 16 + fr) * 4 + wc] = sq[ai][m];
+    }
+    asm volatile("s_waitcnt lgkmcnt(0)" ::: "memory"); __builtin_amdgcn_s_barrier(); asm volatile("" ::: "memory");
+    const int t = threadIdx.x;
+    if (t < 256) { const f32x4 p = *(const LAS f32x4*)(red + t * 4); atomicAdd(dst + (size_t)t * dst_stride, (p[0] + p[1]) + (p[2] + p[3])); }
+}
 struct EpiPV {
-    static constexpr bool PERM = true;
-    bf16_t* Y; float* ysq;
+    static constexpr bool PERM = true, PRELOAD = false;
+    bf16_t* Y; float* ysq; LAS float* red;
     __device__ __forceinline__ void operator()(AccRef acc, int pm, int pn, int z, int wr, int wc, int fr, int fq) const {
         const int b = z >> 2, h = z & 3;
         const int row0 = b * SEQ + pm * BM + wr * 64 + fr, col0 = h * 512 + pn * BM + wc * 32 + 8 * fq;
+        float sqs[2][4];
 #pragma unroll
         for (int ai = 0; ai < 2; ++ai)
 #pragma unroll
@@ -259,110 +326,164 @@
                 for (int bj = 0; bj < 2; ++bj) { const f32x4 v0 = acc[ai][bj][m][0], v1 = acc[ai][bj][m][1];
                     s += (v0[0] * v0[0] + v0[1] * v0[1]) + (v0[2] * v0[2] + v0[3] * v0[3]) + (v1[0] * v1[0] + v1[1] * v1[1]) + (v1[2] * v1[2] + v1[3] * v1[3]);
                     *(u32x4*)(rowp + bj * HALF) = pack8(v0, v1); }
-                s += __shfl_xor(s, 16); s += __shfl_xor(s, 32);
-                if (fq == 0) atomicAdd(ysq + (size_t)row * 4 + h, s); }
+                s += __shfl_xor(s, 16); s += __shfl_xor(s, 32); sqs[ai][m] = s; }
+        publish_row_sums(red, sqs, wr, wc, fr, fq, ysq + (size_t)(b * SEQ + pm * BM) * 4 + h, 4);
     }
 };
 struct EpiGlu {
-    static constexpr bool PERM = true;
-    const bf16_t *YS, *Y, *G, *GR, *GS; const float* ysq; const float* bglu; bf16_t* O;
+    static constexpr bool PERM = true, PRELOAD = false;
+    const bf16_t *YS, *Y, *T, *GS; const float* ysq; const float* bglu; bf16_t* O;
     __device__ __forceinline__ void operator()(AccRef acc, int pm, int pn, int z, int wr, int wc, int fr, int fq) const {
         const int row0 = pm * BM + wr * 64 + fr, col0 = pn * BM + wc * 32 + 8 * fq, h = pn >> 1;
-#pragma unroll
-        for (int ai = 0; ai < 2; ++ai)
-#pragma unroll
-            for (int m = 0; m < 4; ++m) { const int row = row0 + ai * HALF + m * 16; const float rsn = 1.0f / sqrtf(ysq[(size_t)row * 4 + h] * (1.0f / 512.0f) + EPS);
-#pragma unroll
-                for (int bj = 0; bj < 2; ++bj) { const size_t off = (size_t)row * DM + col0 + bj * HALF;
-                    const u32x4 ys = *(const u32x4*)(YS + off), yy = *(const u32x4*)(Y + off), gg = *(const u32x4*)(G + off), gr = *(const u32x4*)(GR + off), gs = *(const u32x4*)(GS + off);
-                    const f32x4 b0 = *(const f32x4*)(bglu + col0 + bj * HALF), b1 = *(const f32x4*)(bglu + col0 + bj * HALF + 4);
-                    f32x4 o0, o1;
-#pragma unroll
-                    for (int q = 0; q < 4; ++q) { const float a = (q < 2) ? acc[ai][bj][m][0][2 * q] + b0[2 * q] : acc[ai][bj][m][1][2 * q - 4] + b1[2 * q - 4];
-                        const float a2 = (q < 2) ? acc[ai][bj][m][0][2 * q + 1] + b0[2 * q + 1] : acc[ai][bj][m][1][2 * q - 3] + b1[2 * q - 3];
-                        const float r0 = bf_lo(gr[q]) * bf_lo(gg[q]) * bf_lo(yy[q]) * rsn + bf_lo(gs[q]) * bf_lo(ys[q]) * fast_sigmoid(a);
-                        const float r1 = bf_hi(gr[q]) * bf_hi(gg[q]) * bf_hi(yy[q]) * rsn + bf_hi(gs[q]) * bf_hi(ys[q]) * fast_sigmoid(a2);
-                        if (q < 2) { o0[2 * q] = r0; o0[2 * q + 1] = r1; } else { o1[2 * q - 4] = r0; o1[2 * q - 3] = r1; } }
-                    *(u32x4*)(O + off) = pack8(o0, o1); asm volatile("" ::: "memory"); } }
+        f32x4 bv[2][2];
+#pragma unroll
+        for (int bj = 0; bj < 2; ++bj)
+#pragma unroll
+            for (int n = 0; n < 2; ++n) bv[bj][n] = *(const f32x4*)(bglu + col0 + bj * HALF + 4 * n);
+        u32x4 buf[2][4]; float rq[2];
+#define GLU_LOAD(slot, it) do { const int ai_ = (it) >> 3, m_ = ((it) >> 1) & 3, bj_ = (it) & 1; const int row_ = row0 + ai_ * HALF + m_ * 16; const size_t off_ = (size_t)row_ * DM + col0 + bj_ * HALF; \
+        buf[slot][0] = *(const u32x4*)(YS + off_); buf[slot][1] = *(const u32x4*)(Y + off_); buf[slot][2] = *(const u32x4*)(T + off_); buf[slot][3] = *(const u32x4*)(GS + off_); \
+        rq[slot] = ysq[(size_t)row_ * 4 + h]; } while (0)
+        GLU_LOAD(0, 0);
+#pragma unroll
+        for (int it = 0; it < 16; ++it) {
+            if (it + 1 < 16) GLU_LOAD((it + 1) & 1, it + 1);
+            asm volatile("" ::: "memory");
+            const int ai = it >> 3, m = (it >> 1) & 3, bj = it & 1, sl = it & 1;
+            const size_t off = (size_t)(row0 + ai * HALF + m * 16) * DM + col0 + bj * HALF;
+            const float rsn = 1.0f / sqrtf(rq[sl] * (1.0f / 512.0f) + EPS);
+            const u32x4 ys = buf[sl][0], yy = buf[sl][1], tt = buf[sl][2], gs = buf[sl][3];
+            f32x4 o[2];
+#pragma unroll
+            for (int q = 0; q < 4; ++q) { const int n = q >> 1, j0 = 2 * (q & 1);
+                const float a0 = acc[ai][bj][m][n][j0] + bv[bj][n][j0], a1 = acc[ai][bj][m][n][j0 + 1] + bv[bj][n][j0 + 1];
+                o[n][j0] = bf_lo(tt[q]) * bf_lo(yy[q]) * rsn + bf_lo(gs[q]) * bf_lo(ys[q]) * fast_sigmoid(a0);
+                o[n][j0 + 1] = bf_hi(tt[q]) * bf_hi(yy[q]) * rsn + bf_hi(gs[q]) * bf_hi(ys[q]) * fast_sigmoid(a1); }
+            *(u32x4*)(O + off) = pack8(o[0], o[1]);
+        }
+#undef GLU_LOAD
     }
 };
 struct EpiRes {
-    static constexpr bool PERM = false;
-    const float* xin; float* out;
+    static constexpr bool PERM = false, PRELOAD = true;
+    const float* xin; float* out; bf16_t* xb; float* rsq; LAS float* red;
+    __device__ __forceinline__ void preload(f32x4 (&acc)[2][2][4][2], int pm, int pn, int z, int wr, int wc, int fr, int fq) const {
+        const int row0 = pm * BM + wr * 64 + fr, col0 = pn * BM + wc * 32 + 4 * fq;
+#pragma unroll
+        for (int ai = 0; ai < 2; ++ai)
+#pragma unroll
+            for (int m = 0; m < 4; ++m) { const size_t off = (size_t)(row0 + ai * HALF + m * 16) * DM + col0;
+#pragma unroll
+                for (int bj = 0; bj < 2; ++bj)
+#pragma unroll
+                    for (int n = 0; n < 2; ++n) acc[ai][bj][m][n] = *(const f32x4*)(xin + off + bj * HALF + n * 16); }
+    }
     __device__ __forceinline__ void operator()(AccRef acc, int pm, int pn, int z, int wr, int wc, int fr, int fq) const {
         const int row0 = pm * BM + wr * 64 + fr, col0 = pn * BM + wc * 32 + 4 * fq;
-#pragma unroll
-        for (int ai = 0; ai < 2; ++ai)
-#pragma unroll
-            for (int m = 0; m < 4; ++m) { const size_t off = (size_t)(row0 + ai * HALF + m * 16) * DM + col0;
+        float sqs[2][4];
+#pragma unroll
+        for (int ai = 0; ai < 2; ++ai)
+#pragma unroll
+            for (int m = 0; m < 4; ++m) { const int row = row0 + ai * HALF + m * 16; const size_t off = (size_t)row * DM + col0; float sq = 0.f;
 #pragma unroll
                 for (int bj = 0; bj < 2; ++bj)
 #pragma unroll
-                    for (int n = 0; n < 2; ++n) { const f32x4 xv = *(const f32x4*)(xin + off + bj * HALF + n * 16); *(f32x4*)(out + off + bj * HALF + n * 16) = xv + acc[ai][bj][m][n]; }
-                asm volatile("" ::: "memory"); }
+                    for (int n = 0; n < 2; ++n) { const f32x4 v = acc[ai][bj][m][n]; *(f32x4*)(out + off + bj * HALF + n * 16) = v;
+                        if (xb) { u32x2 w; w.x = cvt_pk_bf16(v[0], v[1]); w.y = cvt_pk_bf16(v[2], v[3]); *(u32x2*)(xb + off + bj * HALF + n * 16) = w; }
+                        sq += (v[0] * v[0] + v[1] * v[1]) + (v[2] * v[2] + v[3] * v[3]); }
+                sq += __shfl_xor(sq, 16); sq += __shfl_xor(sq, 32); sqs[ai][m] = sq; }
+        publish_row_sums(red, sqs, wr, wc, fr, fq, rsq + pm * BM, 1);
     }
 };
 struct EpiFfnUp {
-    static constexpr bool PERM = true;
-    bf16_t* Hm;
+    static constexpr bool PERM = true, PRELOAD = false;
+    bf16_t* Hm; const float* rsq;
     __device__ __forceinline__ void operator()(AccRef acc, int pm, int pn, int z, int wr, int wc, int fr, int fq) const {
         const int row0 = pm * BM + wr * 64 + fr, col0 = pn * HALF + wc * 32 + 8 * fq;
-#pragma unroll
-        for (int ai = 0; ai < 2; ++ai)
-#pragma unroll
-            for (int m = 0; m < 4; ++m) { f32x4 v[2];
+        float rrow[2][4];
+#pragma unroll
+        for (int ai = 0; ai < 2; ++ai)
+#pragma unroll
+            for (int m = 0; m < 4; ++m) rrow[ai][m] = rsq[row0 + ai * HALF + m * 16];
+#pragma unroll
+        for (int ai = 0; ai < 2; ++ai)
+#pragma unroll
+            for (int m = 0; m < 4; ++m) rrow[ai][m] = 1.0f / sqrtf(rrow[ai][m] * (1.0f / DM) + EPS);
+#pragma unroll
+        for (int ai = 0; ai < 2; ++ai)
+#pragma unroll
+            for (int m = 0; m < 4; ++m) { f32x4 v[2]; const float rr = rrow[ai][m];
 #pragma unroll
                 for (int n = 0; n < 2; ++n)
 #pragma unroll
-                    for (int j = 0; j < 4; ++j) { const float gt = acc[ai][0][m][n][j]; v[n][j] = gt * fast_sigmoid(gt) * acc[ai][1][m][n][j]; }
+                    for (int j = 0; j < 4; ++j) { const float gt = acc[ai][0][m][n][j] * rr; v[n][j] = gt * fast_sigmoid(gt) * (acc[ai][1][m][n][j] * rr); }
                 *(u32x4*)(Hm + (size_t)(row0 + ai * HALF + m * 16) * DFF + col0) = pack8(v[0], v[1]); }
     }
 };
 
-__device__ __forceinline__ void transpose_item(const float* W, int ldw, int srccol0, bf16_t* WT, int K, int dstrow0, int k0, LAS float* scr, int lane) {
-#pragma unroll 8
-    for (int i = 0; i < 32; ++i) { const int kk = 2 * i + (lane >> 5); scr[kk * 33 + (lane & 31)] = W[(size_t)(k0 + kk) * ldw + srccol0 + (lane & 31)]; }
+__device__ __forceinline__ void transpose_item(const float* W, int ldw, int srccol0, bf16_t* WT, int K, int dstrow0, int k0, LAS float* scr, int lane, const float* gk) {
+    float tv[32];
+#pragma unroll
+    for (int i = 0; i < 32; ++i) tv[i] = W[(size_t)(k0 + 2 * i + (lane >> 5)) * ldw + srccol0 + (lane & 31)];
+#pragma unroll
+    for (int i = 0; i < 32; ++i) scr[(2 * i + (lane >> 5)) * 33 + (lane & 31)] = tv[i];
     asm volatile("s_waitcnt lgkmcnt(0)" ::: "memory");
     const int c = lane & 7;
+    f32x4 g0 = (f32x4){1.f, 1.f, 1.f, 1.f}, g1 = g0;
+    if (gk) { g0 = *(const f32x4*)(gk + k0 + 8 * c); g1 = *(const f32x4*)(gk + k0 + 8 * c + 4); }
 #pragma unroll
     for (int j = 0; j < 4; ++j) { const int n = (lane >> 3) + 8 * j; const LAS float* s = scr + (8 * c) * 33 + n;
-        u32x4 o; o.x = cvt_pk_bf16(s[0 * 33], s[1 * 33]); o.y = cvt_pk_bf16(s[2 * 33], s[3 * 33]); o.z = cvt_pk_bf16(s[4 * 33], s[5 * 33]); o.w = cvt_pk_bf16(s[6 * 33], s[7 * 33]);
+        u32x4 o; o.x = cvt_pk_bf16(s[0 * 33] * g0[0], s[1 * 33] * g0[1]); o.y = cvt_pk_bf16(s[2 * 33] * g0[2], s[3 * 33] * g0[3]); o.z = cvt_pk_bf16(s[4 * 33] * g1[0], s[5 * 33] * g1[1]); o.w = cvt_pk_bf16(s[6 * 33] * g1[2], s[7 * 33] * g1[3]);
         *(u32x4*)(WT + (size_t)(dstrow0 + n) * K + k0 + 8 * c) = o; }
     asm volatile("s_waitcnt lgkmcnt(0)" ::: "memory");
 }
-__device__ __forceinline__ void norm_rows_bf16(const float* x, const float* g, bf16_t* out, int gw, int NGW, int lane) {
+__device__ __forceinline__ void rows_bf16_sumsq(const float* x, bf16_t* xb, float* rsq, int gw, int NGW, int lane) {
     for (int m = gw; m < M_TOK; m += NGW) {
         const f32x4* xr = (const f32x4*)(x + (size_t)m * DM) + lane; f32x4 v[8]; float s = 0.f;
 #pragma unroll
         for (int j = 0; j < 8; ++j) { v[j] = xr[64 * j]; s += (v[j][0] * v[j][0] + v[j][1] * v[j][1]) + (v[j][2] * v[j][2] + v[j][3] * v[j][3]); }
-        const float r = 1.0f / sqrtf(wave_sum(s) * (1.0f / DM) + EPS);
-        u32x2* o = (u32x2*)(out + (size_t)m * DM) + lane;
-#pragma unroll
-        for (int j = 0; j < 8; ++j) { const f32x4 gv = ((const f32x4*)g)[64 * j + lane]; u32x2 w; w.x = cvt_pk_bf16(v[j][0] * r * gv[0], v[j][1] * r * gv[1]); w.y = cvt_pk_bf16(v[j][2] * r * gv[2], v[j][3] * r * gv[3]); o[64 * j] = w; }
-    }
-}
-__device__ __forceinline__ void norm_rows_f32(const float* x, const float* g, float* out, int gw, int NGW, int lane) {
+        s = wave_sum(s);
+        if (lane == 0) rsq[m] = s;
+        u32x2* o = (u32x2*)(xb + (size_t)m * DM) + lane;
+#pragma unroll
+        for (int j = 0; j < 8; ++j) { u32x2 w; w.x = cvt_pk_bf16(v[j][0], v[j][1]); w.y = cvt_pk_bf16(v[j][2], v[j][3]); o[64 * j] = w; }
+    }
+}
+__device__ __forceinline__ void norm_rows_final(float* x, const float* g, const float* rsq, int gw, int NGW, int lane) {
     for (int m = gw; m < M_TOK; m += NGW) {
-        const f32x4* xr = (const f32x4*)(x + (size_t)m * DM) + lane; f32x4 v[8]; float s = 0.f;
-#pragma unroll
-        for (int j = 0; j < 8; ++j) { v[j] = xr[64 * j]; s += (v[j][0] * v[j][0] + v[j][1] * v[j][1]) + (v[j][2] * v[j][2] + v[j][3] * v[j][3]); }
-        const float r = 1.0f / sqrtf(wave_sum(s) * (1.0f / DM) + EPS);
-        f32x4* o = (f32x4*)(out + (size_t)m * DM) + lane;
-#pragma unroll
-        for (int j = 0; j < 8; ++j) { const f32x4 gv = ((const f32x4*)g)[64 * j + lane]; o[64 * j] = v[j] * r * gv; }
-    }
-}
-
-constexpr int S5_BU_PITCH = 132;
-constexpr int S5_XS_PITCH = 136;
-constexpr int S5_WAVE_BYTES = 16 * S5_BU_PITCH * 4 + 16 * S5_XS_PITCH * 2;
+        f32x4* xr = (f32x4*)(x + (size_t)m * DM) + lane; const float r = 1.0f / sqrtf(rsq[m] * (1.0f / DM) + EPS);
+#pragma unroll
+        for (int j = 0; j < 8; ++j) { const f32x4 gv = ((const f32x4*)g)[64 * j + lane]; xr[64 * j] = xr[64 * j] * r * gv; }
+    }
+}
+
+__device__ __forceinline__ void prep_a(CParams* pp, int ly, LAS float* scr, int gw, int NGW, int lane, int gtid, int gthreads) {
+    unsigned char* ws = pp->ws;
+    bf16_t* WinT = (bf16_t*)(ws + WS_WIN); bf16_t* WgluT = (bf16_t*)(ws + WS_WGLU); bf16_t* WoutT = (bf16_t*)(ws + WS_WOUT);
+    float* ysq = (float*)(ws + WS_YSQ); float* rsb = (float*)(ws + WS_RSB);
+    const float* win = pp->in[2] + (size_t)ly * DM * 12288; const float* wglu = pp->in[12] + (size_t)ly * DM * DM; const float* wout = pp->in[14] + (size_t)ly * DM * DM;
+    constexpr int I_IN = 32 * 384, I_SQ = 32 * 64;
+    for (int it = gw; it < I_IN + 2 * I_SQ; it += NGW) {
+        int r = it;
+        if (r < I_IN) { const int kb = r / 384, nb = r % 384; const int tl = nb >> 3, w8 = nb & 7;
+            const int sb = nb < 64 ? nb : (tl < 24 ? (w8 < 4 ? 128 + (tl - 8) * 4 + w8 : 256 + (tl - 8) * 4 + (w8 - 4)) : (tl < 32 ? nb : (tl < 40 ? nb + 64 : nb - 256))); transpose_item(win, 12288, sb * 32, WinT, DM, nb * 32, kb * 64, scr, lane, pp->in[1] + ly * DM); continue; }
+        r -= I_IN;
+        if (r < I_SQ) { const int kb = r / 64, nb = r % 64; transpose_item(wglu, DM, nb * 32, WgluT, DM, nb * 32, kb * 64, scr, lane, nullptr); continue; }
+        r -= I_SQ;
+        { const int kb = r / 64, nb = r % 64; transpose_item(wout, DM, nb * 32, WoutT, DM, nb * 32, kb * 64, scr, lane, nullptr); }
+    }
+    for (int e = gtid; e < M_TOK * 4; e += gthreads) ysq[e] = 0.f;
+    for (int e = gtid; e < M_TOK; e += gthreads) rsb[e] = 0.f;
+}
+
+constexpr int S5_PITCH = 136;
+constexpr int S5_WAVE_BYTES = 32 * S5_PITCH * 2;
 __device__ __forceinline__ void s5_phase(LAS unsigned char* lds, CParams* pp, int layer, int G, int c) {
     int tid_ = threadIdx.x; asm volatile("" : "+v"(tid_));
     const int tid = tid_, wid = __builtin_amdgcn_readfirstlane(tid >> 6), lane = tid & 63;
     const int gl = wid & 3, dir = wid >> 2;
-    LAS float* bu = (LAS float*)(lds + wid * S5_WAVE_BYTES);
-    LAS bf16_t* xs = (LAS bf16_t*)(lds + wid * S5_WAVE_BYTES + 16 * S5_BU_PITCH * 4);
-    bf16_t* U = (bf16_t*)(pp->ws + WS_U); float* YP = (float*)(pp->ws + WS_YPART);
+    LAS bf16_t* xb = (LAS bf16_t*)(lds + wid * S5_WAVE_BYTES);
+    const bf16_t* U = (const bf16_t*)(pp->ws + WS_U); bf16_t* YS = (bf16_t*)(pp->ws + WS_YS); bf16_t* YP = (bf16_t*)(pp->ws + WS_YPART);
     const int l15 = lane & 15, lq = lane >> 4;
     for (int task = c; task < 256; task += G) {
         const int b = task >> 5, g = (task & 31) * 4 + gl;
@@ -391,44 +512,128 @@
             const unsigned w0 = cvt_pk_bf16(cr[0], -ci[0]), w1 = cvt_pk_bf16(cr[1], -ci[1]), w2 = cvt_pk_bf16(cr[2], -ci[2]), w3 = cvt_pk_bf16(cr[3], -ci[3]);
             bf16x8 f; f[0] = (short)(w0 & 0xffff); f[1] = (short)(w0 >> 16); f[2] = (short)(w1 & 0xffff); f[3] = (short)(w1 >> 16); f[4] = (short)(w2 & 0xffff); f[5] = (short)(w2 >> 16); f[6] = (short)(w3 & 0xffff); f[7] = (short)(w3 >> 16);
             Cf[kb] = f; }
-        const float dsk = pp->in[11][layer * DM + g * 16 + l15];
+        const f32x4 dsk = *(const f32x4*)(pp->in[11] + layer * DM + g * 16 + 4 * lq);
         float xr = 0.f, xi = 0.f;
-        for (int k = 0; k < 128; ++k) {
-            if (k == 64) { __threadfence(); __syncthreads(); __threadfence(); }
-            const int ch = dir ? 127 - k : k;
-            const size_t tok0 = (size_t)b * SEQ + ch * 16;
-            bf16x8 Af = (bf16x8){0, 0, 0, 0, 0, 0, 0, 0};
-            if (lq < 2) Af = *(const bf16x8*)(U + (tok0 + l15) * DM + g * 16 + lq * 8);
-            float uo[4];
-#pragma unroll
-            for (int r = 0; r < 4; ++r) uo[r] = __uint_as_float(((unsigned)U[(tok0 + 4 * lq + r) * DM + g * 16 + l15]) << 16);
-#pragma unroll
-            for (int cb = 0; cb < 8; ++cb) { f32x4 d = __builtin_amdgcn_mfma_f32_16x16x32_bf16(Af, Bf[cb], (f32x4){0.f, 0.f, 0.f, 0.f}, 0, 0, 0);
-#pragma unroll
-                for (int r = 0; r < 4; ++r) bu[(4 * lq + r) * S5_BU_PITCH + cb * 16 + l15] = d[r]; }
+        const size_t colA = (size_t)g * 16 + (lq & 1) * 8, colO = (size_t)g * 16 + 4 * lq;
+#define S5_TOK(kk, tb) ((size_t)b * SEQ + (size_t)(dir ? 63 - (kk) : (kk)) * 32 + (tb) * 16 + l15)
+        bf16x8 Af_n[2]; u32x2 uo_n[2]; u32x2 yp_n[2];
+#pragma unroll
+        for (int tb = 0; tb < 2; ++tb) { const size_t t0 = S5_TOK(0, tb); Af_n[tb] = *(const bf16x8*)(U + t0 * DM + colA); uo_n[tb] = *(const u32x2*)(U + t0 * DM + colO); yp_n[tb] = (u32x2){0u, 0u}; }
+        for (int k = 0; k < 64; ++k) {
+            if (k == 32) { __syncthreads();
+#pragma unroll
+                for (int tb = 0; tb < 2; ++tb) yp_n[tb] = *(const u32x2*)(YP + S5_TOK(32, tb) * DM + colO); }
+            bf16x8 Af[2];
+#pragma unroll
+            for (int tb = 0; tb < 2; ++tb) { Af[tb] = Af_n[tb]; if (lq >= 2) Af[tb] = (bf16x8){0, 0, 0, 0, 0, 0, 0, 0}; }
+            if (k + 1 < 64) {
+#pragma unroll
+                for (int tb = 0; tb < 2; ++tb) Af_n[tb] = *(const bf16x8*)(U + S5_TOK(k + 1, tb) * DM + colA); }
+#pragma unroll
+            for (int tb = 0; tb < 2; ++tb)
+#pragma unroll
+                for (int cb = 0; cb < 8; ++cb) { const f32x4 d = __builtin_amdgcn_mfma_f32_16x16x32_bf16(Bf[cb], Af[tb], (f32x4){0.f, 0.f, 0.f, 0.f}, 0, 0, 0);
+                    u32x2 w; w.x = cvt_pk_bf16(d[0], d[1]); w.y = cvt_pk_bf16(d[2], d[3]);
+                    *(LAS u32x2*)(xb + (tb * 16 + l15) * S5_PITCH + cb * 16 + 4 * lq) = w; }
             asm volatile("s_waitcnt lgkmcnt(0)" ::: "memory");
-#pragma unroll
-            for (int s = 0; s < 16; ++s) { const int t = dir ? 15 - s : s;
-                const float br = bu[t * S5_BU_PITCH + 2 * lane], bi = bu[t * S5_BU_PITCH + 2 * lane + 1];
-                const float nr = lbr * xr - lbi * xi + br, ni = lbr * xi + lbi * xr + bi; xr = nr; xi = ni;
-                *(LAS unsigned*)(xs + t * S5_XS_PITCH + 2 * lane) = cvt_pk_bf16(xr, xi); }
+            { unsigned bw[32];
+#pragma unroll
+              for (int s = 0; s < 32; ++s) bw[s] = *(const LAS unsigned*)(xb + (dir ? 31 - s : s) * S5_PITCH + 2 * lane);
+              f32x2_t xv = {xr, xi}; const f32x2_t lrr = {lbr, lbr}, lii = {-lbi, lbi};
+#pragma unroll
+              for (int s = 0; s < 32; ++s) { const f32x2_t bv = {bf_lo(bw[s]), bf_hi(bw[s])};
+                  f32x2_t nv = lrr * xv + bv; nv = lii * xv.yx + nv; xv = nv; bw[s] = cvt_pk_bf16(xv.x, xv.y); }
+              xr = xv.x; xi = xv.y;
+#pragma unroll
+              for (int s = 0; s < 32; ++s) *(LAS unsigned*)(xb + (dir ? 31 - s : s) * S5_PITCH + 2 * lane) = bw[s]; }
             asm volatile("s_waitcnt lgkmcnt(0)" ::: "memory");
-            f32x4 y = (f32x4){0.f, 0.f, 0.f, 0.f};
-#pragma unroll
-            for (int kb = 0; kb < 4; ++kb) { const bf16x8 xa = *(const LAS bf16x8*)(xs + l15 * S5_XS_PITCH + kb * 32 + lq * 8); y = __builtin_amdgcn_mfma_f32_16x16x32_bf16(xa, Cf[kb], y, 0, 0, 0); }
+            f32x4 y[2];
+#pragma unroll
+            for (int tb = 0; tb < 2; ++tb) { y[tb] = (f32x4){0.f, 0.f, 0.f, 0.f};
+#pragma unroll
+                for (int kb = 0; kb < 4; ++kb) { const bf16x8 xa = *(const LAS bf16x8*)(xb + (tb * 16 + l15) * S5_PITCH + kb * 32 + lq * 8); y[tb] = __builtin_amdgcn_mfma_f32_16x16x32_bf16(Cf[kb], xa, y[tb], 0, 0, 0); } }
             asm volatile("s_waitcnt lgkmcnt(0)" ::: "memory");
-            if (k < 64) {
-#pragma unroll
-                for (int r = 0; r < 4; ++r) YP[(tok0 + 4 * lq + r) * DM + g * 16 + l15] = y[r];
-            } else {
-#pragma unroll
-                for (int r = 0; r < 4; ++r) { const size_t o = (tok0 + 4 * lq + r) * DM + g * 16 + l15; const float tot = y[r] + YP[o] + dsk * uo[r];
-                    const float zz = 0.7978845608f * (tot + 0.044715f * tot * tot * tot); const float ge = tot * fast_sigmoid(2.0f * zz);
-                    U[o] = (bf16_t)(cvt_pk_bf16(ge, 0.f) & 0xffff); }
-            }
+#pragma unroll
+            for (int tb = 0; tb < 2; ++tb) { const size_t tk = S5_TOK(k, tb);
+                if (k < 32) {
+                    { u32x2 w; w.x = cvt_pk_bf16(y[tb][0], y[tb][1]); w.y = cvt_pk_bf16(y[tb][2], y[tb][3]); *(u32x2*)(YP + tk * DM + colO) = w; }
+                } else {
+                    const float uu[4] = {bf_lo(uo_n[tb].x), bf_hi(uo_n[tb].x), bf_lo(uo_n[tb].y), bf_hi(uo_n[tb].y)}; float ge[4];
+                    const float ypv[4] = {bf_lo(yp_n[tb].x), bf_hi(yp_n[tb].x), bf_lo(yp_n[tb].y), bf_hi(yp_n[tb].y)};
+#pragma unroll
+                    for (int r = 0; r < 4; ++r) { const float tot = y[tb][r] + ypv[r] + dsk[r] * uu[r];
+                        const float zz = 0.7978845608f * (tot + 0.044715f * tot * tot * tot); ge[r] = tot * fast_sigmoid(2.0f * zz); }
+                    u32x2 w; w.x = cvt_pk_bf16(ge[0], ge[1]); w.y = cvt_pk_bf16(ge[2], ge[3]);
+                    *(u32x2*)(YS + tk * DM + colO) = w;
+                } }
+            if (k + 1 < 64) {
+#pragma unroll
+                for (int tb = 0; tb < 2; ++tb) { const size_t tn = S5_TOK(k + 1, tb); if (k >= 31) uo_n[tb] = *(const u32x2*)(U + tn * DM + colO); if (k >= 32) yp_n[tb] = *(const u32x2*)(YP + tn * DM + colO); } }
         }
+#undef S5_TOK
         __syncthreads();
     }
+}
+
+#define XB_TMO      128
+#define XB_XCNT(j)  (256  + 64 * (j))
+#define XB_XSUB(j)  (1280 + 64 * (j))
+#define XB_XGEN(j)  (2304 + 64 * (j))
+#define XB_TOP      3328
+#define XB_TOPGEN   3392
+#define XCD_BAR_WORDS 3456
+#define XB_SPIN_CAP (1u << 20)
+__device__ __forceinline__ unsigned xb_ld(unsigned* p)              { return __hip_atomic_load(p, __ATOMIC_RELAXED, __HIP_MEMORY_SCOPE_AGENT); }
+__device__ __forceinline__ unsigned xb_add(unsigned* p, unsigned v) { return __hip_atomic_fetch_add(p, v, __ATOMIC_RELAXED, __HIP_MEMORY_SCOPE_AGENT); }
+__device__ __forceinline__ unsigned xb_xcc_id() { return (unsigned)__builtin_amdgcn_s_getreg((3 << 11) | 20) & 0xFu; }
+#define XB_SPIN(cond, bar) do { unsigned _sp = 0; while (cond) { __builtin_amdgcn_s_sleep(1); \
+    if ((++_sp & 255u) == 0u) { if (xb_ld(&(bar)[XB_TMO])) break; if (_sp > XB_SPIN_CAP) { atomicAdd(&(bar)[XB_TMO], 1u); break; } } } } while (0)
+struct XcdBarrier { unsigned* bar; unsigned x; volatile LAS unsigned* st; };
+__device__ __forceinline__ XcdBarrier xcd_barrier_post(unsigned* bar, volatile LAS unsigned* st) {
+    XcdBarrier b; b.bar = bar; b.x = xb_xcc_id(); b.st = st;
+    if (threadIdx.x == 0) (void)xb_add(&bar[XB_XCNT(b.x)], 1u);
+    return b;
+}
+__device__ __forceinline__ void xcd_barrier_complete(unsigned* bar, unsigned x, unsigned& nloc, unsigned& nx) {
+    const unsigned G = gridDim.x * gridDim.y * gridDim.z;
+    unsigned sum, cnt, mine, sp = 0u;
+    for (;;) {
+        sum = 0u; cnt = 0u; mine = 0u;
+#pragma unroll
+        for (unsigned j = 0; j < 16; ++j) { const unsigned c = xb_ld(&bar[XB_XCNT(j)]); sum += c; cnt += (c > 0u) ? 1u : 0u; mine = (j == x) ? c : mine; }
+        if (sum == G) break;
+        __builtin_amdgcn_s_sleep(1);
+        if ((++sp & 255u) == 0u) { if (xb_ld(&bar[XB_TMO])) break; if (sp > XB_SPIN_CAP) { atomicAdd(&bar[XB_TMO], 1u); break; } }
+    }
+    nloc = mine > 0u ? mine : 1u; nx = cnt > 0u ? cnt : 1u;
+}
+__device__ __forceinline__ void xcd_barrier(const XcdBarrier& b) {
+    asm volatile("s_waitcnt vmcnt(0)" ::: "memory");
+    __syncthreads();
+    if (threadIdx.x == 0) {
+        unsigned* bar = b.bar;
+        __builtin_amdgcn_s_waitcnt(0);
+        unsigned nloc = b.st[0], nx = b.st[1];
+        if (nloc == 0u) { xcd_barrier_complete(bar, b.x, nloc, nx); b.st[0] = nloc; b.st[1] = nx; }
+        const unsigned old = xb_add(&bar[XB_XSUB(b.x)], 1u);
+        const unsigned gen = old / nloc;
+        if (old + 1u == (gen + 1u) * nloc) {
+            __builtin_amdgcn_fence(__ATOMIC_RELEASE, "agent");
+            asm volatile("s_waitcnt vmcnt(0)" ::: "memory");
+            const unsigned og = xb_add(&bar[XB_TOP], 1u);
+            const unsigned tg = og / nx;
+            if (og + 1u == (tg + 1u) * nx) xb_add(&bar[XB_TOPGEN], 1u);
+            else XB_SPIN(xb_ld(&bar[XB_TOPGEN]) == tg, bar);
+            __builtin_amdgcn_fence(__ATOMIC_ACQUIRE, "agent");
+            xb_add(&bar[XB_XGEN(b.x)], 1u);
+            asm volatile("s_waitcnt vmcnt(0)" ::: "memory");
+        } else {
+            XB_SPIN(xb_ld(&bar[XB_XGEN(b.x)]) == gen, bar);
+            __builtin_amdgcn_fence(__ATOMIC_ACQUIRE, "agent");
+            asm volatile("s_waitcnt vmcnt(0)" ::: "memory");
+        }
+    }
+    __syncthreads();
 }
 
 __global__ void __launch_bounds__(512, 2) mega_fwd(Params p_) {
@@ -436,8 +641,17 @@
     LAS unsigned char* lds = (LAS unsigned char*)lds_raw;
     cg::grid_group grid = cg::this_grid();
     const int ph_lo = p_.ph_lo, ph_hi = p_.ph_hi;
+    volatile LAS unsigned* bst = (volatile LAS unsigned*)(lds + STAGE_BYTES);
+    if (threadIdx.x < 4) bst[threadIdx.x] = 0u;
+    __syncthreads();
+    const XcdBarrier xbar = xcd_barrier_post((unsigned*)(p_.ws + WS_BAR), bst);
+    if (ph_lo == 0) {
+        float* ropec = (float*)(p_.ws + WS_ROPE); float* ropes = ropec + SEQ * 128;
+        for (int e = blockIdx.x * 512 + threadIdx.x; e < SEQ * 128; e += gridDim.x * 512) { const int pos = e >> 7, i = e & 127;
+            const float inv = 1.0f / (float)exp((double)i * (1.0 / 128.0) * 9.210340371976184); float sn, cs; sincos_acc((float)pos * inv, sn, cs); ropec[e] = cs; ropes[e] = sn; }
+    }
     for (int ph = ph_lo; ph < ph_hi; ++ph) {
-        if (ph > ph_lo) grid.sync();
+        if (ph > ph_lo) { if (ph_hi > 4096) grid.sync(); else xcd_barrier(xbar); }
         CParams* pp = (CParams*)__builtin_amdgcn_kernarg_segment_ptr(); asm volatile("" : "+s"(pp));
         int tid_ = threadIdx.x; asm volatile("" : "+v"(tid_));
         const int tid = tid_, wave = __builtin_amdgcn_readfirstlane(tid >> 6), lane = tid & 63;
@@ -445,78 +659,67 @@
         unsigned char* ws = pp->ws; float* outp = pp->out;
         bf16_t* WinT = (bf16_t*)(ws + WS_WIN); bf16_t* WgluT = (bf16_t*)(ws + WS_WGLU); bf16_t* WoutT = (bf16_t*)(ws + WS_WOUT);
         bf16_t* WguT = (bf16_t*)(ws + WS_WGU); bf16_t* WdT = (bf16_t*)(ws + WS_WD);
-        float* ropec = (float*)(ws + WS_ROPE); float* ropes = ropec + SEQ * 128; float* ysq = (float*)(ws + WS_YSQ);
+        float* ropec = (float*)(ws + WS_ROPE); float* ropes = ropec + SEQ * 128; float* ysq = (float*)(ws + WS_YSQ); float* rsa = (float*)(ws + WS_RSA); float* rsb = (float*)(ws + WS_RSB);
         bf16_t* Qb = (bf16_t*)(ws + WS_Q); bf16_t* Kb = (bf16_t*)(ws + WS_K); bf16_t* Yb = (bf16_t*)(ws + WS_Y); bf16_t* Vt = (bf16_t*)(ws + WS_VT);
         bf16_t* Gb = (bf16_t*)(ws + WS_G); bf16_t* Ub = (bf16_t*)(ws + WS_U); bf16_t* GRb = (bf16_t*)(ws + WS_GR); bf16_t* GSb = (bf16_t*)(ws + WS_GS);
         bf16_t* Pb = (bf16_t*)(ws + WS_P); bf16_t* Hb = (bf16_t*)(ws + WS_H); bf16_t* Mg = (bf16_t*)(ws + WS_MERGED); bf16_t* Hm = (bf16_t*)(ws + WS_HMID);
         LAS float* scr = (LAS float*)(lds + wave * 16384);
-        const int layer = ph / 10, sub = ph % 10;
-        if (ph == 20) { if ((PH_MASK >> 10) & 1) norm_rows_f32(outp, pp->in[19], outp, gw, NGW, lane); continue; }
+        const int layer = ph >= PER_LAYER ? 1 : 0, sub = ph >= PER_LAYER ? ph - PER_LAYER + 1 : ph;
+        if (ph == 2 * PER_LAYER - 1) { norm_rows_final(outp, pp->in[19], rsa, gw, NGW, lane); continue; }
         const float* xcur = (layer == 0) ? pp->in[0] : outp;
         switch (sub) {
-        case 0: if (!((PH_MASK >> 0) & 1)) break; {
-            const float* win = pp->in[2] + (size_t)layer * DM * 12288; const float* wglu = pp->in[12] + (size_t)layer * DM * DM; const float* wout = pp->in[14] + (size_t)layer * DM * DM;
-            constexpr int I_IN = 32 * 384, I_SQ = 32 * 64;
-            for (int it = gw; it < I_IN + 2 * I_SQ; it += NGW) {
-                int r = it;
-                if (r < I_IN) { const int kb = r / 384, nb = r % 384; const int sb = nb < 64 ? nb : (nb < 320 ? nb + 64 : nb - 256); transpose_item(win, 12288, sb * 32, WinT, DM, nb * 32, kb * 64, scr, lane); continue; }
-                r -= I_IN;
-                if (r < I_SQ) { const int kb = r / 64, nb = r % 64; transpose_item(wglu, DM, nb * 32, WgluT, DM, nb * 32, kb * 64, scr, lane); continue; }
-                r -= I_SQ;
-                { const int kb = r / 64, nb = r % 64; transpose_item(wout, DM, nb * 32, WoutT, DM, nb * 32, kb * 64, scr, lane); }
-            }
-            if (layer == 0) {
-                for (int e = c * 512 + tid; e < SEQ * 128; e += G * 512) { const int pos = e >> 7, i = e & 127;
-                    const float inv = 1.0f / (float)exp((double)i * (1.0 / 128.0) * 9.210340371976184); float sn, cs; sincos_acc((float)pos * inv, sn, cs); ropec[e] = cs; ropes[e] = sn; }
-            }
-            for (int e = c * 512 + tid; e < M_TOK * 4; e += G * 512) ysq[e] = 0.f;
-            norm_rows_bf16(xcur, pp->in[1] + layer * DM, Hb, gw, NGW, lane);
+        case 0: {
+            prep_a(pp, 0, scr, gw, NGW, lane, c * 512 + tid, G * 512);
+            rows_bf16_sumsq(xcur, Hb, rsa, gw, NGW, lane);
             __syncthreads();
         } break;
-        case 1: if (!((PH_MASK >> 1) & 1)) break; {
+        case 1: {
             { GemmD g{}; g.A = Hb; g.Bt = WinT; g.lda = DM; g.ldb = DM; g.K = DM; g.nM = 64; g.nN = 40; g.nZ = 1; g.zdiv = 1;
-              EpiIn E{Qb, Gb, ropec, ropes}; gemm_phase(lds, g, E, G, c); }
+              EpiIn E{Qb, Gb, ropec, ropes, rsa}; gemm_phase(lds, g, E, G, c); }
             { GemmD g{}; g.A = WinT + (size_t)10240 * DM; g.Bt = Hb; g.lda = DM; g.ldb = DM; g.K = DM; g.nM = 8; g.nN = 64; g.nZ = 1; g.zdiv = 1;
-              EpiBf16 E{Vt, M_TOK}; gemm_phase(lds, g, E, G, c); }
+              EpiBf16 E{Vt, M_TOK, rsa}; gemm_phase(lds, g, E, G, c); }
         } break;
-        case 2: if (!((PH_MASK >> 2) & 1)) break; s5_phase(lds, pp, layer, G, c); break;
-        case 3: if (!((PH_MASK >> 3) & 1)) break; {
+        case 2: s5_phase(lds, pp, layer, G, c); break;
+        case 3: {
             GemmD g{}; g.A = Qb; g.Bt = Kb; g.lda = 1024; g.ldb = 1024; g.K = 256; g.nM = 8; g.nN = 8; g.nZ = 32; g.zdiv = 4;
             g.sA1 = (long long)SEQ * 1024; g.sA2 = 256; g.sB1 = (long long)SEQ * 1024; g.sB2 = 256;
             EpiS E{Pb, pp->in[3] + layer * 8}; gemm_phase(lds, g, E, G, c);
         } break;
-        case 4: if (!((PH_MASK >> 4) & 1)) break; {
-            GemmD g{}; g.A = Pb; g.Bt = Vt; g.lda = SEQ; g.ldb = M_TOK; g.K = SEQ; g.nM = 8; g.nN = 2; g.nZ = 32; g.zdiv = 4;
+        case 4: {
+            GemmD g{}; g.A = Pb; g.Bt = Vt; g.lda = SEQ; g.ldb = M_TOK; g.K = SEQ; g.nM = 8; g.nN = 2; g.nZ = 32; g.zdiv = 4; g.rev = 1;
             g.sA1 = (long long)4 * SEQ * SEQ; g.sA2 = (long long)SEQ * SEQ; g.sB1 = SEQ; g.sB2 = (long long)512 * M_TOK;
-            EpiPV E{Yb, ysq}; gemm_phase(lds, g, E, G, c);
+            EpiPV E{Yb, ysq, (LAS float*)(lds + RED_OFF)}; gemm_phase(lds, g, E, G, c);
         } break;
-        case 5: if (!((PH_MASK >> 5) & 1)) break; {
-            GemmD g{}; g.A = Ub; g.Bt = WgluT; g.lda = DM; g.ldb = DM; g.K = DM; g.nM = 64; g.nN = 8; g.nZ = 1; g.zdiv = 1;
-            EpiGlu E{Ub, Yb, Gb, GRb, GSb, ysq, pp->in[13] + layer * DM, Mg}; gemm_phase(lds, g, E, G, c);
+        case 5: {
+            GemmD g{}; g.A = (const bf16_t*)(ws + WS_YS); g.Bt = WgluT; g.lda = DM; g.ldb = DM; g.K = DM; g.nM = 64; g.nN = 8; g.nZ = 1; g.zdiv = 1;
+            EpiGlu E{(const bf16_t*)(ws + WS_YS), Yb, Gb, GSb, ysq, pp->in[13] + layer * DM, Mg}; gemm_phase(lds, g, E, G, c);
         } break;
-        case 6: if (!((PH_MASK >> 6) & 1)) break; {
+        case 6: {
+            {
             GemmD g{}; g.A = Mg; g.Bt = WoutT; g.lda = DM; g.ldb = DM; g.K = DM; g.nM = 64; g.nN = 8; g.nZ = 1; g.zdiv = 1;
-            EpiRes E{xcur, outp}; gemm_phase(lds, g, E, G, c);
-        } break;
-        case 7: if (!((PH_MASK >> 7) & 1)) break; {
+            EpiRes E{xcur, outp, (bf16_t*)(ws + WS_XBF), rsb, (LAS float*)(lds + RED_OFF)}; gemm_phase(lds, g, E, G, c);
+            }
+            {
             const float* wg = pp->in[16] + (size_t)layer * DM * DFF; const float* wu = pp->in[17] + (size_t)layer * DM * DFF; const float* wd = pp->in[18] + (size_t)layer * DFF * DM;
             constexpr int I_GU = 32 * 352, I_D = 88 * 64;
             for (int it = gw; it < I_GU + I_D; it += NGW) {
                 int r = it;
-                if (r < I_GU) { const int kb = r / 352, nb = r % 352; const int tile = nb >> 3, w = nb & 7; transpose_item(w < 4 ? wg : wu, DFF, (tile * 4 + (w & 3)) * 32, WguT, DM, nb * 32, kb * 64, scr, lane); continue; }
+                if (r < I_GU) { const int kb = r / 352, nb = r % 352; const int tile = nb >> 3, w = nb & 7; transpose_item(w < 4 ? wg : wu, DFF, (tile * 4 + (w & 3)) * 32, WguT, DM, nb * 32, kb * 64, scr, lane, pp->in[15] + layer * DM); continue; }
                 r -= I_GU;
-                { const int kb = r / 64, nb = r % 64; transpose_item(wd, DM, nb * 32, WdT, DFF, nb * 32, kb * 64, scr, lane); }
+                { const int kb = r / 64, nb = r % 64; transpose_item(wd, DM, nb * 32, WdT, DFF, nb * 32, kb * 64, scr, lane, nullptr); }
             }
-            norm_rows_bf16(outp, pp->in[15] + layer * DM, Hb, gw, NGW, lane);
+            for (int e = c * 512 + tid; e < M_TOK; e += G * 512) rsa[e] = 0.f;
             __syncthreads();
+            }
         } break;
-        case 8: if (!((PH_MASK >> 8) & 1)) break; {
-            GemmD g{}; g.A = Hb; g.Bt = WguT; g.lda = DM; g.ldb = DM; g.K = DM; g.nM = 64; g.nN = 44; g.nZ = 1; g.zdiv = 1;
-            EpiFfnUp E{Hm}; gemm_phase(lds, g, E, G, c);
+        case 7: {
+            GemmD g{}; g.A = (const bf16_t*)(ws + WS_XBF); g.Bt = WguT; g.lda = DM; g.ldb = DM; g.K = DM; g.nM = 64; g.nN = 44; g.nZ = 1; g.zdiv = 1;
+            EpiFfnUp E{Hm, rsb}; gemm_phase(lds, g, E, G, c);
         } break;
-        case 9: if (!((PH_MASK >> 9) & 1)) break; {
-            GemmD g{}; g.A = Hm; g.Bt = WdT; g.lda = DFF; g.ldb = DFF; g.K = DFF; g.nM = 64; g.nN = 8; g.nZ = 1; g.zdiv = 1;
-            EpiRes E{outp, outp}; gemm_phase(lds, g, E, G, c);
+        case 8: {
+            GemmD g{}; g.A = Hm; g.Bt = WdT; g.lda = DFF; g.ldb = DFF; g.K = DFF; g.nM = 64; g.nN = 8; g.nZ = 1; g.zdiv = 1; g.rev = 1;
+            EpiRes E{outp, outp, layer == 1 ? (bf16_t*)nullptr : (bf16_t*)(ws + WS_XBM), rsa, (LAS float*)(lds + RED_OFF)}; gemm_phase(lds, g, E, G, c);
+            if (layer == 0) { prep_a(pp, 1, scr, gw, NGW, lane, c * 512 + tid, G * 512); __syncthreads(); }
         } break;
         }
     }
@@ -535,15 +738,12 @@
         if (grid <= 0) grid = 256;
     }
     if (grid < 0) return;
+    if (hipMemsetAsync((char*)d_ws + WS_BAR, 0, XCD_BAR_WORDS * sizeof(unsigned), stream) != hipSuccess) { fprintf(stderr, "kernel_launch: memset of the barrier words failed\n"); return; }
     Params p{};
     for (int i = 0; i < 20; ++i) p.in[i] = (const float*)d_in[i];
     p.out = (float*)d_out; p.ws = (unsigned char*)d_ws;
-#if MULTI_LAUNCH
-    for (int ph = 0; ph < NPHASE; ++ph) { p.ph_lo = ph; p.ph_hi = ph + 1; hipLaunchKernelGGL(mega_fwd, dim3(grid), dim3(512), LDS_BYTES, stream, p); }
-#else
     p.ph_lo = 0; p.ph_hi = NPHASE;
     void* args[] = {&p};
     hipError_t e = hipLaunchCooperativeKernel((const void*)mega_fwd, dim3(grid), dim3(512), args, LDS_BYTES, stream);
     if (e != hipSuccess) fprintf(stderr, "kernel_launch: cooperative launch failed: %s (grid %d)\n", hipGetErrorString(e), grid);
-#endif
-}
+}
```
